# Optimization experiments

Hardware: AMD Instinct MI355X
Metric: run time of the kernel (lower is better)

## Reference

```python
"""Hybrid autoregressive decoder trunk of DEPTH layers with parallel head groups (Hymba-style).

Each layer:
  adaLN: (shift, scale, gate) x 2 = silu(c) @ W_ada + b_ada          c: (BATCH, D_MODEL)
  mixer sub-layer: h = RMSNorm(x) * (1 + scale_a) + shift_a
    one combined input projection h @ W_in, columns partitioned into
      GLA group  : q, k, v, output gate, low-rank decay input  (4 heads, dk=64, dv=128)
      MLA group  : q latent, kv latent, shared rotary key        (4 heads, nope=128, rope=64, v=128)
    GLA: gated linear attention with data-dependent diagonal decay, chunked (chunk 64), head RMSNorm + swish gate
    MLA: low-rank q / kv compression with latent RMSNorm, decoupled rotary key shared over heads,
         per-head QK RMSNorm, causal softmax attention swept in 128-query blocks
    concat [GLA heads | MLA heads] -> one output projection; x += gate_a * out
  channel sub-layer: h = RMSNorm(x) * (1 + scale_f) + shift_f; x += gate_f * (relu(h W1)^2 W2)
Inputs: x (BATCH, SEQ, D_MODEL) f32, c (BATCH, D_MODEL) f32, positions (BATCH, SEQ) int32,
        per-layer weights stacked on a leading DEPTH axis.
Output: (BATCH, SEQ, D_MODEL).
"""
import jax, jax.numpy as jnp
from jax import lax

D_MODEL = 1024
BATCH = 4
SEQ = 8192
DEPTH = 2

GLA_HEADS = 4
GLA_DK = 64
GLA_DV = 128
GLA_GATE_RANK = 16
GLA_TAU = 16.0
GLA_CHUNK = 64
MLA_HEADS = 4
MLA_NOPE = 128
MLA_ROPE = 64
MLA_V = 128
MLA_Q_RANK = 256
MLA_KV_RANK = 128
ROPE_THETA = 10000.0
ATTN_BLOCK = 128
D_GLA = GLA_HEADS * GLA_DV
D_MLA = MLA_HEADS * MLA_V
D_MIX = D_GLA + D_MLA
D_FF = 4 * D_MODEL
N_MOD = 6
RMS_EPS = 1e-6
IN_SIZES = (GLA_HEADS * GLA_DK, GLA_HEADS * GLA_DK, D_GLA, D_GLA, GLA_GATE_RANK,
            MLA_Q_RANK, MLA_KV_RANK, MLA_ROPE)
D_IN = sum(IN_SIZES)


def split_cols(t, sizes):
    idx = []
    acc = 0
    for s in sizes[:-1]:
        acc += s
        idx.append(acc)
    return jnp.split(t, idx, axis=-1)


def rms_norm(x, gain=None):
    xf = x.astype(jnp.float32)
    y = xf * lax.rsqrt(jnp.mean(xf * xf, axis=-1, keepdims=True) + RMS_EPS)
    if gain is not None:
        y = y * gain.astype(jnp.float32)
    return y.astype(x.dtype)


def rope_tables(positions):
    inv_freq = ROPE_THETA ** (-jnp.arange(0, MLA_ROPE, 2, dtype=jnp.float32) / MLA_ROPE)
    ang = positions.astype(jnp.float32)[..., None] * inv_freq
    return jnp.cos(ang), jnp.sin(ang)


def apply_rope(t, cos, sin):
    t = t.astype(jnp.float32)
    half = t.shape[-1] // 2
    t1, t2 = t[..., :half], t[..., half:]
    return jnp.concatenate([t1 * cos - t2 * sin, t2 * cos + t1 * sin], axis=-1)


def gla_chunked(q, k, v, log_a):
    """Causal gated linear attention. q, k, log_a: (B, S, H, dk); v: (B, S, H, dv).
    S_t = diag(alpha_t) S_{t-1} + k_t^T v_t ;  o_t = q_t S_t   (evaluated chunkwise)."""
    B, S, H, dk = q.shape
    dv = v.shape[-1]
    C = GLA_CHUNK
    N = S // C

    def to_chunks(t):
        return t.reshape(B, N, C, H, t.shape[-1]).transpose(1, 0, 3, 2, 4)

    causal = jnp.tril(jnp.ones((C, C), dtype=bool))

    def step(state, inp):
        qc, kc, vc, gc = inp
        b = jnp.cumsum(gc, axis=2)
        o_inter = jnp.einsum('bhcd,bhde->bhce', qc * jnp.exp(b), state)
        diff = b[:, :, :, None, :] - b[:, :, None, :, :]
        decay = jnp.exp(jnp.where(causal[:, :, None], diff, -jnp.inf))
        attn = jnp.sum(qc[:, :, :, None, :] * kc[:, :, None, :, :] * decay, axis=-1)
        o_intra = jnp.einsum('bhij,bhje->bhie', attn, vc)
        b_last = b[:, :, -1:, :]
        k_dec = kc * jnp.exp(b_last - b)
        state = jnp.exp(b_last[:, :, 0, :])[..., None] * state + jnp.einsum('bhcd,bhce->bhde', k_dec, vc)
        return state, o_inter + o_intra

    state0 = jnp.zeros((B, H, dk, dv), dtype=jnp.float32)
    _, o = lax.scan(step, state0, (to_chunks(q), to_chunks(k), to_chunks(v), to_chunks(log_a)))
    return o.transpose(1, 0, 3, 2, 4).reshape(B, S, H, dv)


def mla_attention(q_nope, q_pe, k_nope, k_pe, v):
    """Causal softmax attention over 128-query blocks.
    q_nope (B,S,H,NOPE), q_pe (B,S,H,ROPE), k_nope (B,S,H,NOPE), k_pe (B,S,ROPE) shared, v (B,S,H,V)."""
    B, S, H, _ = q_nope.shape
    NB = S // ATTN_BLOCK
    scale = (MLA_NOPE + MLA_ROPE) ** -0.5
    key_idx = jnp.arange(S)

    def blocks(t):
        return t.reshape(B, NB, ATTN_BLOCK, *t.shape[2:]).swapaxes(0, 1)

    def one_block(args):
        qn, qp, blk = args
        s = (jnp.einsum('bqhd,bkhd->bhqk', qn, k_nope).astype(jnp.float32)
             + jnp.einsum('bqhr,bkr->bhqk', qp, k_pe).astype(jnp.float32)) * scale
        q_idx = blk * ATTN_BLOCK + jnp.arange(ATTN_BLOCK)
        mask = key_idx[None, :] <= q_idx[:, None]
        p = jax.nn.softmax(jnp.where(mask, s, -jnp.inf), axis=-1)
        return jnp.einsum('bhqk,bkhe->bqhe', p.astype(v.dtype), v)

    out = lax.map(one_block, (blocks(q_nope), blocks(q_pe), jnp.arange(NB)))
    return out.swapaxes(0, 1).reshape(B, S, H, v.shape[-1])


def hybrid_mixer(h, cos, sin, w_in, w_gate_up, b_gate, gla_out_norm, q_a_norm, w_q_up,
                 kv_a_norm, w_kv_up, q_norm_nope, k_norm_nope, q_norm_rope, k_norm_rope, w_out):
    B, S, _ = h.shape
    proj = h @ w_in
    g_q, g_k, g_v, g_o, g_a, m_q, m_kv, m_kpe = split_cols(proj, IN_SIZES)

    q = g_q.reshape(B, S, GLA_HEADS, GLA_DK).astype(jnp.float32) * (GLA_DK ** -0.5)
    k = g_k.reshape(B, S, GLA_HEADS, GLA_DK).astype(jnp.float32)
    v = g_v.reshape(B, S, GLA_HEADS, GLA_DV).astype(jnp.float32)
    log_a = jax.nn.log_sigmoid((g_a @ w_gate_up + b_gate).astype(jnp.float32)) / GLA_TAU
    log_a = log_a.reshape(B, S, GLA_HEADS, GLA_DK)
    o = gla_chunked(q, k, v, log_a)
    o = rms_norm(o, gla_out_norm) * jax.nn.silu(g_o.reshape(B, S, GLA_HEADS, GLA_DV).astype(jnp.float32))
    gla_out = o.reshape(B, S, D_GLA).astype(h.dtype)

    qh = (rms_norm(m_q, q_a_norm) @ w_q_up).reshape(B, S, MLA_HEADS, MLA_NOPE + MLA_ROPE)
    q_nope, q_pe = qh[..., :MLA_NOPE], qh[..., MLA_NOPE:]
    q_nope = rms_norm(q_nope, q_norm_nope)
    q_pe = apply_rope(rms_norm(q_pe, q_norm_rope), cos[:, :, None, :], sin[:, :, None, :])
    kv = (rms_norm(m_kv, kv_a_norm) @ w_kv_up).reshape(B, S, MLA_HEADS, MLA_NOPE + MLA_V)
    k_nope, mv = kv[..., :MLA_NOPE], kv[..., MLA_NOPE:]
    k_nope = rms_norm(k_nope, k_norm_nope)
    k_pe = apply_rope(rms_norm(m_kpe, k_norm_rope), cos, sin)
    mla_out = mla_attention(q_nope, q_pe, k_nope, k_pe, mv).reshape(B, S, D_MLA)

    mixed = jnp.concatenate([gla_out, mla_out.astype(gla_out.dtype)], axis=-1)
    return mixed @ w_out


def setup_inputs(seed: int = 0) -> dict:
    key = jax.random.key(seed)
    ks = jax.random.split(key, 24)
    f32 = jnp.float32

    def w(k, shape, fan_in):
        return jax.random.normal(k, shape, f32) * (fan_in ** -0.5)

    def gain(k, shape):
        return 1.0 + 0.02 * jax.random.normal(k, shape, f32)

    x = jax.random.normal(ks[0], (BATCH, SEQ, D_MODEL), f32)
    c = jax.random.normal(ks[1], (BATCH, D_MODEL), f32)
    offsets = jax.random.randint(ks[2], (BATCH, 1), 0, 1024, dtype=jnp.int32)
    positions = (offsets + jnp.arange(SEQ, dtype=jnp.int32)[None, :]).astype(jnp.int32)
    return {
        'x': x,
        'c': c,
        'positions': positions,
        'w_ada': w(ks[3], (DEPTH, D_MODEL, N_MOD * D_MODEL), D_MODEL),
        'b_ada': 0.02 * jax.random.normal(ks[4], (DEPTH, N_MOD * D_MODEL), f32),
        'w_in': w(ks[5], (DEPTH, D_MODEL, D_IN), D_MODEL),
        'w_gate_up': w(ks[6], (DEPTH, GLA_GATE_RANK, GLA_HEADS * GLA_DK), GLA_GATE_RANK),
        'b_gate': 0.1 * jax.random.normal(ks[7], (DEPTH, GLA_HEADS * GLA_DK), f32),
        'gla_out_norm': gain(ks[8], (DEPTH, GLA_DV)),
        'q_a_norm': gain(ks[9], (DEPTH, MLA_Q_RANK)),
        'w_q_up': w(ks[10], (DEPTH, MLA_Q_RANK, MLA_HEADS * (MLA_NOPE + MLA_ROPE)), MLA_Q_RANK),
        'kv_a_norm': gain(ks[11], (DEPTH, MLA_KV_RANK)),
        'w_kv_up': w(ks[12], (DEPTH, MLA_KV_RANK, MLA_HEADS * (MLA_NOPE + MLA_V)), MLA_KV_RANK),
        'q_norm_nope': gain(ks[13], (DEPTH, MLA_NOPE)),
        'k_norm_nope': gain(ks[14], (DEPTH, MLA_NOPE)),
        'q_norm_rope': gain(ks[15], (DEPTH, MLA_ROPE)),
        'k_norm_rope': gain(ks[16], (DEPTH, MLA_ROPE)),
        'w_out': w(ks[17], (DEPTH, D_MIX, D_MODEL), D_MIX),
        'w_mlp_up': w(ks[18], (DEPTH, D_MODEL, D_FF), D_MODEL),
        'w_mlp_down': w(ks[19], (DEPTH, D_FF, D_MODEL), D_FF),
    }


def reference(x, c, positions, w_ada, b_ada, w_in, w_gate_up, b_gate, gla_out_norm, q_a_norm,
              w_q_up, kv_a_norm, w_kv_up, q_norm_nope, k_norm_nope, q_norm_rope, k_norm_rope,
              w_out, w_mlp_up, w_mlp_down):
    cos, sin = rope_tables(positions)
    cond = jax.nn.silu(c)
    for l in range(DEPTH):
        mod = (cond @ w_ada[l] + b_ada[l])[:, None, :]
        shift_a, scale_a, gate_a, shift_f, scale_f, gate_f = jnp.split(mod, N_MOD, axis=-1)
        h = rms_norm(x) * (1.0 + scale_a) + shift_a
        mix = hybrid_mixer(h, cos, sin, w_in[l], w_gate_up[l], b_gate[l], gla_out_norm[l],
                           q_a_norm[l], w_q_up[l], kv_a_norm[l], w_kv_up[l], q_norm_nope[l],
                           k_norm_nope[l], q_norm_rope[l], k_norm_rope[l], w_out[l])
        x = x + gate_a * mix
        h = rms_norm(x) * (1.0 + scale_f) + shift_f
        x = x + gate_f * (jnp.square(jax.nn.relu(h @ w_mlp_up[l])) @ w_mlp_down[l])
    return x
```

## Files before the change

### kernel.hip

```cpp
#include <hip/hip_runtime.h>
#include <hip/hip_bf16.h>
#include <hip/hip_cooperative_groups.h>
#include <cstdio>
#include <cstdint>
#include <cmath>
namespace cg = cooperative_groups;
#define LAS __attribute__((address_space(3)))
__device__ __forceinline__ int opaque_tid() { int t = threadIdx.x; asm volatile("" : "+v"(t)); return t; }
__device__ __forceinline__ int opaque_int(int v) { asm volatile("" : "+s"(v)); return v; }
namespace pg8 {
#define PG8_LAS __attribute__((address_space(3)))
typedef unsigned short bf16_t;
typedef short bf16x8 __attribute__((ext_vector_type(8)));
typedef float f32x4 __attribute__((ext_vector_type(4)));
typedef unsigned u32x4 __attribute__((ext_vector_type(4)));
constexpr int BM = 256, BK = 64, HALF = 128, HTB = HALF * BK * 2  , STAGE_BYTES = 8 * HTB, NXCD = 8, WGM = 8;

__host__ __device__ __forceinline__ int lds_byte(int r, int c) { const int st = (r >> 4) * 2 + (c >> 5), rr = r & 15, cc = c & 31, ob = rr * 64 + cc * 2; return st * 1024 + (ob ^ (((ob >> 9) & 1) << 5)); }
__host__ __device__ __forceinline__ void stage_rc(int b, int& R, int& C) { const int st = b / 1024, sb = b % 1024, swz = sb ^ (((sb >> 9) & 1) << 5); R = (st >> 1) * 16 + swz / 64; C = (st & 1) * 32 + (swz % 64) / 2; }
__host__ __device__ __forceinline__ int perm32(int rho) { const int n = rho >> 4, i = rho & 15; return 8 * (i >> 2) + 4 * n + (i & 3); }

struct Unit { int pm, pn; };
struct Gemm { const bf16_t* A; const bf16_t* Bt; int M, N, K; };

struct StaticOrder {
    int nM, nN, nwg, G, c;
    __host__ __device__ void init(int M, int N, int G_, int c_) { nM = M / BM; nN = N / BM; nwg = nM * nN; G = G_; c = c_; }
    __host__ __device__ bool next(int i, Unit& u) const {
        const long L = (long)i * G + c; if (L >= nwg) return false;
        int wgid = (int)L; { const int q = nwg / NXCD, r = nwg % NXCD, xcd = wgid % NXCD, off = wgid / NXCD; wgid = (xcd < r ? xcd * (q + 1) : r * (q + 1) + (xcd - r) * q) + off; }
        const int nig = WGM * nN, gid = wgid / nig, fm = gid * WGM, gsz = (nM - fm) < WGM ? (nM - fm) : WGM;
        u.pm = fm + ((wgid % nig) % gsz); u.pn = (wgid % nig) / gsz; return true;
    }
    __device__ __forceinline__ void a_ready(const Unit&) const {}
    __device__ __forceinline__ void done(const Unit&) const {}
};

__device__ __forceinline__ unsigned cvt_pk_bf16(float lo, float hi) { unsigned r; asm volatile("v_cvt_pk_bf16_f32 %0, %1, %2" : "=v"(r) : "v"(lo), "v"(hi)); return r; }
typedef float f32x2 __attribute__((ext_vector_type(2)));
__device__ __forceinline__ f32x2 gelu_pk(f32x2 v) {
    const f32x2 av = __builtin_elementwise_abs(v), d = av * 0.2316418882f + 1.0f;
    f32x2 t; t.x = __builtin_amdgcn_rcpf(d.x); t.y = __builtin_amdgcn_rcpf(d.y);
    f32x2 q = t * 0.5307027145f + (-0.7265760135f); q = q * t + 0.7107068705f; q = q * t + (-0.142248368f); q = q * t + 0.127414796f; q = q * t;
    const f32x2 s = (v * v) * (-0.72134752044f);
    f32x2 e; e.x = __builtin_amdgcn_exp2f(s.x); e.y = __builtin_amdgcn_exp2f(s.y);
    const f32x2 m = v * (q * e), r = v - m;
    f32x2 o; o.x = v.x < 0.f ? m.x : r.x; o.y = v.y < 0.f ? m.y : r.y; return o;
}

template <int ACT  > struct EpiBf16 {
    static constexpr bool PERM = true, AFTER_DRAIN = false; static_assert(ACT == 0 || ACT == 1 || ACT == 2, "EpiBf16: ACT is 0 (none), 1 (gelu_pk) or 2 (relu squared)");
    bf16_t* O; int ldc; const float* bias; int split_cols; size_t split_stride; float scale0; const float* rowss = nullptr; int bstride = 0;
    __device__ __forceinline__ void operator()(const f32x4 (&acc)[2][2][4][2], const Unit& u, int wr, int wc, int fr, int fq) const {
        const int row0 = u.pm * BM + wr * 64 + fr; int colt = u.pn * BM; bf16_t* base = O;
        float sc = 1.f; if (split_cols) { const int t = colt / split_cols; base += (size_t)t * split_stride; colt -= t * split_cols; if (t == 0) sc = scale0; }
        const int col0 = colt + wc * 32 + 8 * fq, bcol0 = u.pn * BM + wc * 32 + 8 * fq;
        const float* bias = this->bias ? this->bias + (size_t)(u.pm >> 5) * bstride : nullptr;
        f32x4 bv[2][2];
#pragma unroll
        for (int bj = 0; bj < 2; ++bj)
#pragma unroll
            for (int n = 0; n < 2; ++n) bv[bj][n] = bias ? *(const f32x4*)(bias + bcol0 + bj * HALF + 4 * n) : (f32x4){0.f, 0.f, 0.f, 0.f};
#pragma unroll
        for (int ai = 0; ai < 2; ++ai)
#pragma unroll
            for (int m = 0; m < 4; ++m) { bf16_t* rowp = base + (size_t)(row0 + ai * HALF + m * 16) * ldc + col0;
                const float rs = rowss ? __builtin_amdgcn_rsqf(rowss[row0 + ai * HALF + m * 16] * (1.0f / 1024.0f) + 1e-6f) : 1.0f;
#pragma unroll
                for (int bj = 0; bj < 2; ++bj) { f32x4 v0 = acc[ai][bj][m][0] * rs + bv[bj][0], v1 = acc[ai][bj][m][1] * rs + bv[bj][1];
                    if (ACT == 1) { f32x2 a = gelu_pk((f32x2){v0[0], v0[1]}), b = gelu_pk((f32x2){v0[2], v0[3]}), c = gelu_pk((f32x2){v1[0], v1[1]}), d = gelu_pk((f32x2){v1[2], v1[3]});
                        v0 = (f32x4){a.x, a.y, b.x, b.y}; v1 = (f32x4){c.x, c.y, d.x, d.y}; }
                    if (ACT == 2) { v0 = __builtin_elementwise_max(v0, (f32x4){0.f, 0.f, 0.f, 0.f}); v1 = __builtin_elementwise_max(v1, (f32x4){0.f, 0.f, 0.f, 0.f}); v0 = v0 * v0; v1 = v1 * v1; }
                    v0 = v0 * sc; v1 = v1 * sc; u32x4 w; w.x = cvt_pk_bf16(v0[0], v0[1]); w.y = cvt_pk_bf16(v0[2], v0[3]); w.z = cvt_pk_bf16(v1[0], v1[1]); w.w = cvt_pk_bf16(v1[2], v1[3]);
                    *(u32x4*)(rowp + bj * HALF) = w; } }
    }
};
template <class Epi, class Sched, bool ALIGN_EPI = false, bool SP2 = false>
__device__ __forceinline__ void gemm_phase(PG8_LAS unsigned char* lds, const Gemm g, const Sched& S, const Epi& E) {
    const int tid = opaque_tid(), wid = __builtin_amdgcn_readfirstlane(tid >> 6), lane = tid & 63, wr = wid >> 2, wc = wid & 3, fr = lane & 15, fq = lane >> 4;
    const int K = g.K, nt = K / BK;
    unsigned voffA[2], voffB[2];
#pragma unroll
    for (int i = 0; i < 2; ++i) { int R, C; stage_rc(tid * 16 + i * 8192, R, C); const int Rb = Epi::PERM ? ((R & ~31) + perm32(R & 31)) : R;
        voffA[i] = (unsigned)(R * K + C) * 2u; voffB[i] = (unsigned)(Rb * K + C) * 2u; }
    const size_t kstep = (size_t)(BK * 2);
    const size_t hstep = (size_t)HALF * K * 2;
    const size_t tstep = 2 * hstep;
    const unsigned ldsw = (unsigned)wid * 1024u;
    const int aoff = lds_byte(wr * 64 + fr, fq * 8), boff = lds_byte(wc * 32 + fr, fq * 8);
#define PG8_SA(b, h) (((b) * 2 + (h)) * HTB)
#define PG8_SB(b, h) ((4 + (b) * 2 + (h)) * HTB)
#define PG8_STAGE(bufoff, gbase, voff) do { _Pragma("unroll") for (int _i = 0; _i < 2; ++_i) \
        __builtin_amdgcn_global_load_lds((const unsigned*)((const char*)(gbase) + (voff)[_i]), (PG8_LAS unsigned*)(lds + (bufoff) + ldsw + _i * 8192), 16, 0, 0); } while (0)
#define PG8_LDA(dst, b, h) do { _Pragma("unroll") for (int m = 0; m < 4; ++m) _Pragma("unroll") for (int k = 0; k < 2; ++k) dst[m][k] = *(const PG8_LAS bf16x8*)(lds + PG8_SA(b, h) + aoff + m * 2048 + k * 1024); } while (0)
#define PG8_LDB(dst, b, h) do { _Pragma("unroll") for (int n = 0; n < 2; ++n) _Pragma("unroll") for (int k = 0; k < 2; ++k) dst[n][k] = *(const PG8_LAS bf16x8*)(lds + PG8_SB(b, h) + boff + n * 2048 + k * 1024); } while (0)
#define PG8_MMA(ai, bj, At, Bt) do { __builtin_amdgcn_s_setprio(1); _Pragma("unroll") for (int m = 0; m < 4; ++m) _Pragma("unroll") for (int n = 0; n < 2; ++n) _Pragma("unroll") for (int k = 0; k < 2; ++k) \
        acc[ai][bj][m][n] = __builtin_amdgcn_mfma_f32_16x16x32_bf16(Bt[n][k], At[m][k], acc[ai][bj][m][n], 0, 0, 0); __builtin_amdgcn_s_setprio(0); } while (0)
#define PG8_WAIT_V(n) asm volatile("s_waitcnt vmcnt(" #n ")" ::: "memory")
#define PG8_WAIT_L(n) asm volatile("s_waitcnt lgkmcnt(" #n ")" ::: "memory")
#define PG8_BAR __builtin_amdgcn_s_barrier()
#define PG8_SCHED __builtin_amdgcn_sched_barrier(0)
    Unit cur, nxt; int ui = 0;
    if (!S.next(0, cur)) return;
    f32x4 acc[2][2][4][2];
#pragma unroll
    for (int a = 0; a < 2; ++a)
#pragma unroll
        for (int b = 0; b < 2; ++b)
#pragma unroll
            for (int m = 0; m < 4; ++m)
#pragma unroll
                for (int n = 0; n < 2; ++n) acc[a][b][m][n] = (f32x4){0.f, 0.f, 0.f, 0.f};
    bf16x8 At[4][2], B0[2][2], B1[2][2];
    const char* cA = (const char*)g.A + (size_t)cur.pm * tstep; const char* cB = (const char*)g.Bt + (size_t)cur.pn * tstep;
    S.a_ready(cur);
    if constexpr (SP2) {
        PG8_STAGE(PG8_SB(0, 0), cB, voffB); PG8_STAGE(PG8_SB(0, 1), cB + hstep, voffB); PG8_STAGE(PG8_SA(0, 0), cA, voffA); PG8_STAGE(PG8_SA(0, 1), cA + hstep, voffA);
        if (wr == 1) PG8_BAR;
        PG8_WAIT_V(2); PG8_BAR;
        PG8_STAGE(PG8_SB(1, 0), cB + kstep, voffB); PG8_STAGE(PG8_SA(1, 0), cA + kstep, voffA); PG8_STAGE(PG8_SB(1, 1), cB + hstep + kstep, voffB);
        PG8_WAIT_V(6); PG8_BAR;
    } else {
        PG8_STAGE(PG8_SB(0, 0), cB, voffB); PG8_STAGE(PG8_SA(0, 0), cA, voffA); PG8_STAGE(PG8_SB(0, 1), cB + hstep, voffB); PG8_STAGE(PG8_SA(0, 1), cA + hstep, voffA);
        if (wr == 1) PG8_BAR;
        PG8_WAIT_V(4); PG8_BAR;
        PG8_STAGE(PG8_SB(1, 0), cB + kstep, voffB); PG8_STAGE(PG8_SA(1, 0), cA + kstep, voffA); PG8_STAGE(PG8_SB(1, 1), cB + hstep + kstep, voffB);
        PG8_WAIT_V(6); PG8_BAR;
    }
    for (;;) {
        const bool has_next = S.next(ui + 1, nxt);
        const char* nA = has_next ? (const char*)g.A + (size_t)nxt.pm * tstep : cA; const char* nB = has_next ? (const char*)g.Bt + (size_t)nxt.pn * tstep : cB;
        for (int t = 0; t < nt; t += 2) {
            const bool last = (t == nt - 2);
            const char* a1 = cA + (size_t)(t + 1) * kstep;
            const char* a2 = last ? nA : cA + (size_t)(t + 2) * kstep; const char* b2 = last ? nB : cB + (size_t)(t + 2) * kstep;
            const char* a3 = a2 + kstep; const char* b3 = b2 + kstep;
            if (last && has_next) S.a_ready(nxt);
            if constexpr (SP2) {
            PG8_LDB(B0, 0, 0); PG8_LDB(B1, 0, 1); PG8_SCHED; PG8_LDA(At, 0, 0); PG8_STAGE(PG8_SA(1, 1), a1 + hstep, voffA);
            PG8_WAIT_V(8); PG8_WAIT_L(0); PG8_BAR; PG8_MMA(0, 0, At, B0); PG8_MMA(0, 1, At, B1); PG8_BAR; PG8_SCHED;
            PG8_LDA(At, 0, 1); PG8_STAGE(PG8_SB(0, 0), b2, voffB); PG8_STAGE(PG8_SB(0, 1), b2 + hstep, voffB); PG8_STAGE(PG8_SA(0, 0), a2, voffA);
            PG8_WAIT_V(8); PG8_WAIT_L(0); PG8_BAR; PG8_MMA(1, 0, At, B0); PG8_MMA(1, 1, At, B1); PG8_BAR; PG8_SCHED;
            PG8_LDB(B0, 1, 0); PG8_LDB(B1, 1, 1); PG8_SCHED; PG8_LDA(At, 1, 0); PG8_STAGE(PG8_SA(0, 1), a2 + hstep, voffA);
            PG8_WAIT_V(8); PG8_WAIT_L(0); PG8_BAR; PG8_MMA(0, 0, At, B0); PG8_MMA(0, 1, At, B1); PG8_BAR; PG8_SCHED;
            PG8_LDA(At, 1, 1); PG8_STAGE(PG8_SB(1, 0), b3, voffB); PG8_STAGE(PG8_SB(1, 1), b3 + hstep, voffB); PG8_STAGE(PG8_SA(1, 0), a3, voffA);
            PG8_WAIT_V(8); PG8_WAIT_L(0); PG8_BAR; PG8_MMA(1, 0, At, B0); PG8_MMA(1, 1, At, B1); PG8_BAR; PG8_SCHED;
            } else {
            PG8_LDB(B0, 0, 0); PG8_SCHED; PG8_LDA(At, 0, 0); PG8_STAGE(PG8_SA(1, 1), a1 + hstep, voffA);
            PG8_WAIT_L(8); PG8_BAR; PG8_WAIT_L(0); PG8_MMA(0, 0, At, B0); PG8_BAR; PG8_SCHED;
            PG8_LDB(B1, 0, 1); PG8_STAGE(PG8_SB(0, 0), b2, voffB);
            PG8_BAR; PG8_WAIT_L(0); PG8_MMA(0, 1, At, B1); PG8_BAR;
            PG8_LDA(At, 0, 1); PG8_STAGE(PG8_SA(0, 0), a2, voffA);
            PG8_BAR; PG8_WAIT_L(0); PG8_MMA(1, 0, At, B0); PG8_BAR; PG8_SCHED;
            PG8_STAGE(PG8_SB(0, 1), b2 + hstep, voffB);
            PG8_WAIT_V(6); PG8_BAR; PG8_MMA(1, 1, At, B1); PG8_BAR;
            PG8_LDB(B0, 1, 0); PG8_SCHED; PG8_LDA(At, 1, 0); PG8_STAGE(PG8_SA(0, 1), a2 + hstep, voffA);
            PG8_WAIT_L(8); PG8_BAR; PG8_WAIT_L(0); PG8_MMA(0, 0, At, B0); PG8_BAR; PG8_SCHED;
            PG8_LDB(B1, 1, 1); PG8_STAGE(PG8_SB(1, 0), b3, voffB);
            PG8_BAR; PG8_WAIT_L(0); PG8_MMA(0, 1, At, B1); PG8_BAR;
            PG8_LDA(At, 1, 1); PG8_STAGE(PG8_SA(1, 0), a3, voffA);
            PG8_BAR; PG8_WAIT_L(0); PG8_MMA(1, 0, At, B0); PG8_BAR; PG8_SCHED;
            PG8_STAGE(PG8_SB(1, 1), b3 + hstep, voffB);
            PG8_WAIT_V(6); PG8_BAR; PG8_MMA(1, 1, At, B1); PG8_BAR;
            }
        }
        if constexpr (ALIGN_EPI) { if (wr == 0) PG8_BAR; }
        if constexpr (!Epi::AFTER_DRAIN) { E(acc, cur, wr, wc, fr, fq); S.done(cur); }
        if (!has_next) break;
#pragma unroll
        for (int a = 0; a < 2; ++a)
#pragma unroll
            for (int b = 0; b < 2; ++b)
#pragma unroll
                for (int m = 0; m < 4; ++m)
#pragma unroll
                    for (int n = 0; n < 2; ++n) acc[a][b][m][n] = (f32x4){0.f, 0.f, 0.f, 0.f};
        cur = nxt; cA = nA; cB = nB; ++ui;
        if constexpr (ALIGN_EPI) { if (wr == 1) PG8_BAR; }
    }
    PG8_WAIT_V(0);
    if constexpr (!ALIGN_EPI) { if (wr == 0) PG8_BAR; }
    PG8_BAR;
    if constexpr (Epi::AFTER_DRAIN) { E.fused(acc, cur, wr, wc, fr, fq, lds, wid, lane); S.done(cur); }
#undef PG8_SA
#undef PG8_SB
#undef PG8_STAGE
#undef PG8_LDA
#undef PG8_LDB
#undef PG8_MMA
#undef PG8_WAIT_V
#undef PG8_WAIT_L
#undef PG8_BAR
#undef PG8_SCHED
}
typedef unsigned u32x2 __attribute__((ext_vector_type(2)));
constexpr float RMS_EPS_F = 1e-6f;
struct EpiResGate {
    static constexpr bool PERM = false, AFTER_DRAIN = false;
    const float* xin; float* xout; const float* gate;
    bf16_t* anext; const float* scale_next; float* rss_next;
    __device__ __forceinline__ void operator()(const f32x4 (&acc)[2][2][4][2], const Unit& u, int wr_, int wc_, int fr_, int fq_) const {
        int tx = threadIdx.x; asm volatile("" : "+v"(tx));
        const int fr = tx & 15, fq = (tx >> 4) & 3, wc = (tx >> 6) & 3, wr = tx >> 8;
        const int b = u.pm >> 5;
        const int col0 = u.pn * BM + wc * 32 + 4 * fq;
        const float* gp = gate + (size_t)b * 6144 + col0;
        f32x4 gv[2][2], sv[2][2];
#pragma unroll
        for (int bj = 0; bj < 2; ++bj)
#pragma unroll
            for (int n = 0; n < 2; ++n) { gv[bj][n] = *(const f32x4*)(gp + bj * HALF + n * 16);
                sv[bj][n] = anext ? *(const f32x4*)(scale_next + (size_t)b * 6144 + col0 + bj * HALF + n * 16) + 1.0f : (f32x4){0.f, 0.f, 0.f, 0.f}; }
#pragma unroll
        for (int ai = 0; ai < 2; ++ai)
#pragma unroll
            for (int m = 0; m < 4; ++m) { int row = u.pm * BM + ai * HALF + wr * 64 + m * 16 + fr; asm volatile("" : "+v"(row));
                const size_t off = (size_t)row * 1024 + col0; float ss = 0.f;
#pragma unroll
                for (int bj = 0; bj < 2; ++bj)
#pragma unroll
                    for (int n = 0; n < 2; ++n) { const f32x4 xi = *(const f32x4*)(xin + off + bj * HALF + n * 16);
                        const f32x4 xn = xi + gv[bj][n] * acc[ai][bj][m][n];
                        *(f32x4*)(xout + off + bj * HALF + n * 16) = xn;
                        if (anext) { ss += (xn[0] * xn[0] + xn[1] * xn[1]) + (xn[2] * xn[2] + xn[3] * xn[3]);
                            const f32x4 an = xn * sv[bj][n]; u32x2 w; w.x = cvt_pk_bf16(an[0], an[1]); w.y = cvt_pk_bf16(an[2], an[3]);
                            *(u32x2*)(anext + off + bj * HALF + n * 16) = w; } }
                if (anext) { ss += __shfl_xor(ss, 16); ss += __shfl_xor(ss, 32); if (fq == 0) atomicAdd(rss_next + row, ss); }
                asm volatile("" ::: "memory"); }
    }
};
struct EpiQN {
    static constexpr bool PERM = false, AFTER_DRAIN = false;
    bf16_t* Q; const float* gn_nope; PG8_LAS float* P;
    __device__ __forceinline__ void operator()(const f32x4 (&acc)[2][2][4][2], const Unit& u, int wr_, int wc_, int fr_, int fq_) const {
        int tx = threadIdx.x; asm volatile("" : "+v"(tx));
        const int fr = tx & 15, fq = (tx >> 4) & 3, wc = (tx >> 6) & 3, wr = tx >> 8;
        const int b = u.pm >> 5, s0 = (u.pm & 31) * BM;
#pragma unroll
            for (int ai = 0; ai < 2; ++ai)
#pragma unroll
                for (int m = 0; m < 4; ++m)
#pragma unroll
                    for (int bj = 0; bj < 2; ++bj) { float s = 0.f;
#pragma unroll
                        for (int n = 0; n < 2; ++n) { const f32x4 x = acc[ai][bj][m][n]; s += (x[0] * x[0] + x[1] * x[1]) + (x[2] * x[2] + x[3] * x[3]); }
                        s += __shfl_xor(s, 16); s += __shfl_xor(s, 32);
                        if (fq == 0) P[((ai * HALF + wr * 64 + m * 16 + fr) * 2 + bj) * 4 + wc] = s; }
            asm volatile("s_waitcnt lgkmcnt(0)" ::: "memory"); __builtin_amdgcn_s_barrier(); asm volatile("" ::: "memory");
#pragma unroll
            for (int ai = 0; ai < 2; ++ai)
#pragma unroll
                for (int m = 0; m < 4; ++m) { int rl = ai * HALF + wr * 64 + m * 16 + fr; asm volatile("" : "+v"(rl));
#pragma unroll
                    for (int bj = 0; bj < 2; ++bj) { const f32x4 pp = *(const PG8_LAS f32x4*)(P + (rl * 2 + bj) * 4);
                        const float rr = 1.0f / sqrtf(((pp[0] + pp[1]) + (pp[2] + pp[3])) * (1.0f / 128.0f) + RMS_EPS_F);
                        const int head = 2 * u.pn + bj;
                        const unsigned qoff = (unsigned)(((b * 4 + head) * 8192 + s0 + rl) * 192 + wc * 32 + 4 * fq);
#pragma unroll
                        for (int n = 0; n < 2; ++n) { const f32x4 g = *(const f32x4*)(gn_nope + wc * 32 + n * 16 + 4 * fq);
                            const f32x4 v = acc[ai][bj][m][n] * rr * g; u32x2 w; w.x = cvt_pk_bf16(v[0], v[1]); w.y = cvt_pk_bf16(v[2], v[3]);
                            *(u32x2*)(Q + qoff + n * 16) = w; } }
                    asm volatile("" ::: "memory"); }
    }
};
struct EpiQR {
    static constexpr bool PERM = false, AFTER_DRAIN = false;
    bf16_t* Q; const float* gn_rope; const float* cosT; const float* sinT;
    __device__ __forceinline__ void operator()(const f32x4 (&acc)[2][2][4][2], const Unit& u, int wr_, int wc_, int fr_, int fq_) const {
        int tx = threadIdx.x; asm volatile("" : "+v"(tx));
        const int fr = tx & 15, fq = (tx >> 4) & 3, wc = (tx >> 6) & 3, wr = tx >> 8;
        const int b = u.pm >> 5, s0 = (u.pm & 31) * BM;
#pragma unroll
            for (int ai = 0; ai < 2; ++ai)
#pragma unroll
                for (int m = 0; m < 4; ++m) { int rl = ai * HALF + wr * 64 + m * 16 + fr; asm volatile("" : "+v"(rl)); float s = 0.f;
#pragma unroll
                    for (int bj = 0; bj < 2; ++bj)
#pragma unroll
                        for (int n = 0; n < 2; ++n) { const f32x4 x = acc[ai][bj][m][n]; s += (x[0] * x[0] + x[1] * x[1]) + (x[2] * x[2] + x[3] * x[3]); }
                    s += __shfl_xor(s, 16); s += __shfl_xor(s, 32);
                    const float rr = 1.0f / sqrtf(s * (1.0f / 64.0f) + RMS_EPS_F);
                    const size_t t = (size_t)u.pm * BM + rl;
                    bf16_t* qrow = Q + ((size_t)(b * 4 + wc) * 8192 + s0 + rl) * 192 + 128;
#pragma unroll
                    for (int n = 0; n < 2; ++n) { const int j0 = n * 16 + 4 * fq;
                        const f32x4 c4 = *(const f32x4*)(cosT + t * 32 + j0), s4 = *(const f32x4*)(sinT + t * 32 + j0);
                        const f32x4 g1 = *(const f32x4*)(gn_rope + j0), g2 = *(const f32x4*)(gn_rope + 32 + j0);
                        const f32x4 y1 = acc[ai][0][m][n] * rr * g1, y2 = acc[ai][1][m][n] * rr * g2;
                        const f32x4 o1 = y1 * c4 - y2 * s4, o2 = y2 * c4 + y1 * s4;
                        u32x2 w1, w2; w1.x = cvt_pk_bf16(o1[0], o1[1]); w1.y = cvt_pk_bf16(o1[2], o1[3]); w2.x = cvt_pk_bf16(o2[0], o2[1]); w2.y = cvt_pk_bf16(o2[2], o2[3]);
                        *(u32x2*)(qrow + j0) = w1; *(u32x2*)(qrow + 32 + j0) = w2; }
                    asm volatile("" ::: "memory"); }
    }
};
struct EpiKV {
    static constexpr bool PERM = false, AFTER_DRAIN = false;
    bf16_t* Kb; bf16_t* Vb; const float* gn_k; PG8_LAS float* P;
    __device__ __forceinline__ void operator()(const f32x4 (&acc)[2][2][4][2], const Unit& u, int wr_, int wc_, int fr_, int fq_) const {
        int tx = threadIdx.x; asm volatile("" : "+v"(tx));
        const int fr = tx & 15, fq = (tx >> 4) & 3, wc = (tx >> 6) & 3, wr = tx >> 8;
        const int b = u.pm >> 5, s0 = (u.pm & 31) * BM;
#pragma unroll
        for (int ai = 0; ai < 2; ++ai)
#pragma unroll
            for (int m = 0; m < 4; ++m) { float s = 0.f;
#pragma unroll
                for (int n = 0; n < 2; ++n) { const f32x4 x = acc[ai][0][m][n]; s += (x[0] * x[0] + x[1] * x[1]) + (x[2] * x[2] + x[3] * x[3]); }
                s += __shfl_xor(s, 16); s += __shfl_xor(s, 32);
                if (fq == 0) P[(ai * HALF + wr * 64 + m * 16 + fr) * 4 + wc] = s; }
        asm volatile("s_waitcnt lgkmcnt(0)" ::: "memory"); __builtin_amdgcn_s_barrier(); asm volatile("" ::: "memory");
#pragma unroll
        for (int ai = 0; ai < 2; ++ai)
#pragma unroll
            for (int m = 0; m < 4; ++m) { int rl = ai * HALF + wr * 64 + m * 16 + fr; asm volatile("" : "+v"(rl));
                const f32x4 pp = *(const PG8_LAS f32x4*)(P + rl * 4);
                const float rr = 1.0f / sqrtf(((pp[0] + pp[1]) + (pp[2] + pp[3])) * (1.0f / 128.0f) + RMS_EPS_F);
                const size_t tok = (size_t)(b * 4 + u.pn) * 8192 + s0 + rl;
                bf16_t* krow = Kb + tok * 192; bf16_t* vrow = Vb + tok * 128;
#pragma unroll
                for (int n = 0; n < 2; ++n) { const int d0 = wc * 32 + n * 16 + 4 * fq; const f32x4 g = *(const f32x4*)(gn_k + d0);
                    const f32x4 kx = acc[ai][0][m][n] * rr * g, vx = acc[ai][1][m][n];
                    u32x2 w1, w2; w1.x = cvt_pk_bf16(kx[0], kx[1]); w1.y = cvt_pk_bf16(kx[2], kx[3]); w2.x = cvt_pk_bf16(vx[0], vx[1]); w2.y = cvt_pk_bf16(vx[2], vx[3]);
                    *(u32x2*)(krow + d0) = w1; *(u32x2*)(vrow + d0) = w2; }
                asm volatile("" ::: "memory"); }
    }
};
}
namespace att {
using bf16 = __hip_bfloat16;
typedef short bf16x8 __attribute__((ext_vector_type(8)));
typedef short s16x4 __attribute__((ext_vector_type(4)));
typedef float f32x16 __attribute__((ext_vector_type(16)));
typedef float f32x4 __attribute__((ext_vector_type(4)));
typedef unsigned u32x4 __attribute__((ext_vector_type(4)));
constexpr int DQ = 192, DV = 128, LDO = 1024, SEQL = 8192;
constexpr float SCALE = 0.07216878364870322f;
constexpr float THR = 8.f;
constexpr int NW = 8, QBLK = 32, KVBLK = 64, QB = NW * QBLK;
constexpr int SHM_V = KVBLK * DV * 2, SHM_K = KVBLK * DQ * 2;
constexpr int KPITCH = DQ * 2;
constexpr int LDS_NEED = 2 * SHM_V + 2 * SHM_K + NW * 64 * 4;
#define KSWZ(row, colB) ((row) * 384 + ((colB) ^ (((row) & 7) << 4)))
#define SBAR() __builtin_amdgcn_sched_barrier(0)
__device__ __forceinline__ int v_st(int k, int c) { const int kk = (k & ~0xC) | ((k & 4) << 1) | ((k & 8) >> 1); return ((kk >> 3) * 4 + (c >> 5)) * 512 + ((kk & 7) * 32 + (c & 31)) * 2; }
__device__ __forceinline__ int v_rd_base(int lane) { return ((lane & 3) << 3) | (((lane >> 2) & 3) << 6) | (((lane >> 4) & 1) << 5) | (((lane >> 5) & 1) << 8); }
constexpr int v_rd_off(int d0, int ks, int half) { return d0 * 512 + ks * 4096 + half * 2048; }
__device__ __forceinline__ int crow(int r, int hi) { return (r & 3) + 8 * (r >> 2) + 4 * hi; }
__device__ __forceinline__ unsigned cvtpk(float lo, float hi) { unsigned r; asm volatile("v_cvt_pk_bf16_f32 %0, %1, %2" : "=v"(r) : "v"(lo), "v"(hi)); return r; }
__device__ __forceinline__ bf16x8 load8(const bf16* p) { return *reinterpret_cast<const bf16x8*>(p); }
__device__ __forceinline__ void mask_tile(f32x16& p0, f32x16& p1, int dq) {
    const float NEG = -__builtin_inff();
#pragma unroll
    for (int r = 0; r < 16; ++r) {
        const int c = (r & 3) + 8 * (r >> 2);
        if (dq - c < 0) p0[r] = NEG;
        if (dq - c - 32 < 0) p1[r] = NEG;
    }
}
__device__ __forceinline__ void partialSM(f32x16& p0, f32x16& p1, float& m_reg, float& mn, float& alpha) {
    float pmax = p0[0]; for (int r = 1; r < 16; ++r) pmax = fmaxf(pmax, p0[r]); for (int r = 0; r < 16; ++r) pmax = fmaxf(pmax, p1[r]);
    { auto rr = __builtin_amdgcn_permlane32_swap(__float_as_uint(pmax), __float_as_uint(pmax), false, false);
      pmax = fmaxf(__uint_as_float(rr[0]), __uint_as_float(rr[1])); }
    constexpr float C2 = 1.4426950408889634f * SCALE;
    if (__builtin_expect(__all((pmax - m_reg) * SCALE <= THR), 1)) { mn = m_reg; alpha = 1.f; }
    else { mn = fmaxf(m_reg, pmax); alpha = __builtin_amdgcn_exp2f((m_reg - mn) * C2); m_reg = mn; }
    const float mnL = -mn * C2;
    for (int r = 0; r < 16; ++r) p0[r] = fmaf(p0[r], C2, mnL); for (int r = 0; r < 16; ++r) p1[r] = fmaf(p1[r], C2, mnL);
    for (int r = 0; r < 16; ++r) p0[r] = __builtin_amdgcn_exp2f(p0[r]);
}
__device__ __forceinline__ void finishSM(f32x16& p0, f32x16& p1, float alpha, float& l_reg, bf16x8& pa0, bf16x8& pa1, bf16x8& pa2, bf16x8& pa3) {
    for (int r = 0; r < 16; ++r) p1[r] = __builtin_amdgcn_exp2f(p1[r]);
    float ps = 0; for (int r = 0; r < 16; ++r) ps += p0[r]; for (int r = 0; r < 16; ++r) ps += p1[r];
    { auto rr = __builtin_amdgcn_permlane32_swap(__float_as_uint(ps), __float_as_uint(ps), false, false);
      ps = __uint_as_float(rr[0]) + __uint_as_float(rr[1]); }
    l_reg = l_reg * alpha + ps;
#define PK4(P, B_, OUT) do { unsigned a0 = cvtpk(P[B_+0], P[B_+1]), a1 = cvtpk(P[B_+2], P[B_+3]);                          \
        unsigned b0 = cvtpk(P[B_+4], P[B_+5]), b1 = cvtpk(P[B_+6], P[B_+7]);                                             \
        auto r0 = __builtin_amdgcn_permlane32_swap(a0, b0, false, false); auto r1 = __builtin_amdgcn_permlane32_swap(a1, b1, false, false); \
        u32x4 w = {r0[0], r1[0], r0[1], r1[1]}; OUT = *reinterpret_cast<bf16x8*>(&w); } while (0)
    PK4(p0, 0, pa0); PK4(p0, 8, pa1); PK4(p1, 0, pa2); PK4(p1, 8, pa3);
#undef PK4
}
template <int KB>
__device__ __forceinline__ void qkt(f32x16& p0, f32x16& p1, const char* K_lds, int r32, int hi, const bf16x8* qr) {
    p0 = f32x16{}; p1 = f32x16{};
    const char* kb[4];
#pragma unroll
    for (int dd = 0; dd < 4; ++dd) kb[dd] = K_lds + KB * SHM_K + KSWZ(r32, (dd * 16 + hi * 8) * 2);
#pragma unroll
    for (int d0 = 0; d0 < 12; ++d0) { const char* a = kb[d0 & 3] + (d0 >> 2) * 128;
        bf16x8 b0 = *reinterpret_cast<const bf16x8*>(a);
        bf16x8 b1 = *reinterpret_cast<const bf16x8*>(a + 32 * KPITCH);
        p0 = __builtin_amdgcn_mfma_f32_32x32x16_bf16(b0, qr[d0], p0, 0, 0, 0);
        p1 = __builtin_amdgcn_mfma_f32_32x32x16_bf16(b1, qr[d0], p1, 0, 0, 0); }
}
template <int VB>
__device__ __forceinline__ void pv_tile(f32x16* o, int vb0, bf16x8 pa0, bf16x8 pa1, bf16x8 pa2, bf16x8 pa3) {
#define TRRD(dst, off) asm volatile("ds_read_b64_tr_b16 %0, %1 offset:%2" : "=&v"(dst) : "v"(vb0), "i"(off) : "memory")
#define PV_D0(d0) do { s16x4 l0, l1, l2, l3, h0, h1, h2, h3; constexpr int b_ = VB * SHM_V + v_rd_off(d0, 0, 0);     \
        TRRD(l0, b_); TRRD(h0, b_ + 2048); TRRD(l1, b_ + 4096); TRRD(h1, b_ + 6144); TRRD(l2, b_ + 8192); TRRD(h2, b_ + 10240); TRRD(l3, b_ + 12288); TRRD(h3, b_ + 14336); \
        asm volatile("s_waitcnt lgkmcnt(0)" ::: "memory"); SBAR();   \
        o[d0] = __builtin_amdgcn_mfma_f32_32x32x16_bf16(pa0, (bf16x8){l0[0], l0[1], l0[2], l0[3], h0[0], h0[1], h0[2], h0[3]}, o[d0], 0, 0, 0);   \
        o[d0] = __builtin_amdgcn_mfma_f32_32x32x16_bf16(pa1, (bf16x8){l1[0], l1[1], l1[2], l1[3], h1[0], h1[1], h1[2], h1[3]}, o[d0], 0, 0, 0);   \
        o[d0] = __builtin_amdgcn_mfma_f32_32x32x16_bf16(pa2, (bf16x8){l2[0], l2[1], l2[2], l2[3], h2[0], h2[1], h2[2], h2[3]}, o[d0], 0, 0, 0);   \
        o[d0] = __builtin_amdgcn_mfma_f32_32x32x16_bf16(pa3, (bf16x8){l3[0], l3[1], l3[2], l3[3], h3[0], h3[1], h3[2], h3[3]}, o[d0], 0, 0, 0); } while (0)
    PV_D0(0); PV_D0(1); PV_D0(2); PV_D0(3);
#undef PV_D0
#undef TRRD
}
struct BlockRef { const bf16* Q; const bf16* K; const bf16* V; bf16* O; int P0; };
struct Stage { bf16x8 st_v0, st_v1, st_k0, st_k1, st_k2; };
#define VMW() asm volatile("s_waitcnt vmcnt(0)" ::: "memory")
#define SLOAD_H(Kp, Vp, k0) do { const bf16* vt_ = (Vp) + (size_t)(k0) * DV; const bf16* kt_ = (Kp) + (size_t)(k0) * DQ;     \
                         S.st_v0 = load8(vt_ + voff); S.st_v1 = load8(vt_ + voff + 32 * DV);              \
                         S.st_k0 = load8(kt_ + koff); S.st_k1 = load8(kt_ + koff + 64); S.st_k2 = load8(kt_ + koff + 128); } while (0)
#define SWRITE_HK(bf) do { *(bf16x8*)(K_lds + (bf) * SHM_K + kws) = S.st_k0; *(bf16x8*)(K_lds + (bf) * SHM_K + kws + 128) = S.st_k1; *(bf16x8*)(K_lds + (bf) * SHM_K + kws + 256) = S.st_k2; } while (0)
#define SWRITE_HV(bf) do { *(bf16x8*)(V_lds + (bf) * SHM_V + vst0) = S.st_v0; *(bf16x8*)(V_lds + (bf) * SHM_V + vst1) = S.st_v1; } while (0)
#define SWRITE_H(bf) do { SWRITE_HV(bf); SWRITE_HK(bf); } while (0)
__device__ __forceinline__ void attn_block(const BlockRef& cur, char* lds) {
    const int tid = opaque_tid(), wid = __builtin_amdgcn_readfirstlane(tid >> 6), lane = tid & 63, r32 = lane & 31, hi = lane >> 5;
    const int NT = cur.P0 / KVBLK + QB / KVBLK;
    const int qlo = cur.P0 + wid * QBLK, qm = qlo + r32 - 4 * hi;
    char* V_lds = lds; char* K_lds = lds + 2 * SHM_V;
    float* ws = (float*)(lds + 2 * SHM_V + 2 * SHM_K) + wid * 64; float* li_l = ws, * al_l = ws + 32;
    float m_reg = -1e30f, l_reg = 0; f32x16 o[4] = {};
    const int sr = tid >> 4, sc = (tid & 15) * 8, vst0 = v_st(sr, sc), vst1 = v_st(32 + sr, sc);
    const int kr = tid >> 3, kc = tid & 7, kws = KSWZ(kr, kc * 16);
    const unsigned voff = (unsigned)(sr * DV + sc), koff = (unsigned)(kr * DQ + kc * 8);
    const int vb0 = (int)(uintptr_t)V_lds + v_rd_base(lane);
    const bf16* Kh = cur.K; const bf16* Vh = cur.V;
    Stage S; bf16x8 qr[12];
#pragma unroll
    for (int d0 = 0; d0 < 12; ++d0) qr[d0] = load8(cur.Q + (size_t)(wid * QBLK + r32) * DQ + d0 * 16 + hi * 8);
    SLOAD_H(Kh, Vh, 0); VMW(); SWRITE_H(0);
    __syncthreads();
#define RESC(a) do { if (__any((a) < 1.f)) { if (hi == 0) al_l[r32] = (a); asm volatile("s_waitcnt lgkmcnt(0)" ::: "memory");              \
                     for (int d_ = 0; d_ < 4; ++d_) for (int r = 0; r < 16; ++r) o[d_][r] *= al_l[crow(r, hi)]; } } while (0)
#define KBASE(t) ((t) * KVBLK)
#define MASKT(P0_, P1_, t) do { const int kb_ = KBASE(t); if (kb_ + KVBLK - 1 > qlo) mask_tile(P0_, P1_, qm - kb_); } while (0)
    f32x16 p0, p1; float mn, al; bf16x8 pa0, pa1, pa2, pa3;
#define STEP(t, BUF) do {                                                                                                     \
        qkt<BUF>(p0, p1, K_lds, r32, hi, qr); SBAR();                                                                         \
        if ((t) + 1 < NT) { SLOAD_H(Kh, Vh, KBASE((t) + 1)); SBAR(); }                                                        \
        MASKT(p0, p1, (t)); partialSM(p0, p1, m_reg, mn, al);                                                                 \
        RESC(al);                                                                                                             \
        finishSM(p0, p1, al, l_reg, pa0, pa1, pa2, pa3); SBAR();                                                              \
        pv_tile<BUF>(o, vb0, pa0, pa1, pa2, pa3); SBAR();                                                                     \
        if ((t) + 1 < NT) { VMW(); SWRITE_H(1 - BUF); }                                                                       \
        __syncthreads(); } while (0)
    for (int t = 0; t < NT; t += 2) { STEP(t, 0); STEP(t + 1, 1); }
    if (hi == 0) li_l[r32] = l_reg; asm volatile("s_waitcnt lgkmcnt(0)" ::: "memory");
    float rli[16];
#pragma unroll
    for (int r = 0; r < 16; ++r) rli[r] = __builtin_amdgcn_rcpf(li_l[crow(r, hi)]);
    bf16* Ow = cur.O + (size_t)(wid * QBLK) * LDO;
#pragma unroll
    for (int r = 0; r < 16; ++r) { const int orow = crow(r, hi);
#pragma unroll
        for (int d0 = 0; d0 < 4; ++d0) { const float v = o[d0][r] * rli[r];
            const float vn = __shfl_xor(v, 1);
            if ((r32 & 1) == 0) *(unsigned*)(Ow + (size_t)orow * LDO + d0 * 32 + r32) = cvtpk(v, vn); } }
    __syncthreads();
#undef RESC
#undef KBASE
#undef MASKT
#undef STEP
}
#undef VMW
#undef SLOAD_H
#undef SWRITE_HK
#undef SWRITE_HV
#undef SWRITE_H
struct Item { int bh, qb0, qb1; };
__device__ __forceinline__ Item decode(int L) { Item it; const int xcd = L & 7, k = L >> 3; it.bh = (k >> 4) * 8 + xcd; const int x = k & 15; it.qb0 = x; it.qb1 = 31 - x; return it; }
__device__ __forceinline__ BlockRef mkref(const Item& it, int pass, const bf16* Q, const bf16* K, const bf16* V, bf16* mixed) {
    const int qb = pass ? it.qb1 : it.qb0; BlockRef r;
    r.Q = Q + ((size_t)it.bh * SEQL + (size_t)qb * QB) * DQ; r.K = K + (size_t)it.bh * SEQL * DQ; r.V = V + (size_t)it.bh * SEQL * DV;
    r.O = mixed + ((size_t)(it.bh >> 2) * SEQL + (size_t)qb * QB) * LDO + 512 + (it.bh & 3) * 128; r.P0 = qb * QB;
    return r;
}
__device__ __forceinline__ void attn_phase(char* lds, const bf16* Q, const bf16* K, const bf16* V, bf16* mixed) {
    for (int L = blockIdx.x; L < 256; L += gridDim.x) {
        const Item it = decode(L);
        attn_block(mkref(it, 0, Q, K, V, mixed), lds);
        attn_block(mkref(it, 1, Q, K, V, mixed), lds);
    }
}
#undef KSWZ
#undef SBAR
}
namespace mk {
typedef unsigned short bf16_t;
typedef short bf16x8 __attribute__((ext_vector_type(8)));
typedef float f32x4 __attribute__((ext_vector_type(4)));
typedef float f32x2 __attribute__((ext_vector_type(2)));
typedef float f32x16 __attribute__((ext_vector_type(16)));
typedef unsigned u32x2 __attribute__((ext_vector_type(2)));
typedef unsigned u32x4 __attribute__((ext_vector_type(4)));
constexpr int NB = 4, SEQ = 8192, T = NB * SEQ, DM = 1024, DEPTH = 2, DFF = 4096, NIN = 2048, NMOD = 6 * DM;
constexpr float EPS = 1e-6f;
constexpr size_t MiB = 1u << 20;
constexpr size_t W_IN = 0, W_Q = 4 * MiB, W_KV = W_Q + 384 * 1024, W_O = W_KV + 256 * 1024, W_1 = W_O + 2 * MiB, W_2 = W_1 + 8 * MiB, W_LAYER = 23 * MiB;
static_assert(W_2 + 8 * MiB <= W_LAYER, "weights");
constexpr size_t WS_W = 0, WS_MOD = 46 * MiB, WS_COS = 47 * MiB, WS_SIN = 51 * MiB, WS_HN = 55 * MiB, WS_QN = 119 * MiB, WS_KVN = 135 * MiB,
                 WS_GST = 143 * MiB, WS_GDV = 207 * MiB, WS_R = 208 * MiB, WS_BT = 464 * MiB, WS_RSS = 496 * MiB, WS_BIAS = 497 * MiB, WS_END = 498 * MiB;
constexpr size_t WS_BAR = WS_MOD + 512 * 1024;
constexpr size_t R_PROJ = 0, R_Q = 128 * MiB, R_K = 176 * MiB, R_V = 224 * MiB;
constexpr int LDS_BYTES = 139264 + 64;
constexpr int MISC_OFF = 139264;
constexpr int EPI_OFF = 131072;

__device__ __forceinline__ float bf2f(unsigned short v) { return __uint_as_float((unsigned)v << 16); }
__device__ __forceinline__ unsigned f2bf(float f) { unsigned u = __float_as_uint(f); return (u + 0x7fffu + ((u >> 16) & 1u)) >> 16; }
__device__ __forceinline__ unsigned pk2(float lo, float hi) { return f2bf(lo) | (f2bf(hi) << 16); }
__device__ __forceinline__ float wave_sum(float v) {
#pragma unroll
    for (int o = 1; o < 64; o <<= 1) v += __shfl_xor(v, o);
    return v;
}
__device__ __forceinline__ float half_sum32(float v) {
#pragma unroll
    for (int o = 1; o < 32; o <<= 1) v += __shfl_xor(v, o);
    return v;
}
__device__ __forceinline__ int crow(int r, int hi) { return (r & 3) + 8 * (r >> 2) + 4 * hi; }

__device__ __forceinline__ int src_col(int map, int n) {
    if (map == 1) { if (n < 1536) return n; if (n < 1984) return n + 16; if (n < 2000) return n - 1984 + 1536; return -1; }
    if (map == 2) { if (n < 512) return (n >> 7) * 192 + (n & 127); const int c = n - 512, bj = c >> 7, hd = (c & 127) >> 5, w = c & 31; return hd * 192 + 128 + 32 * bj + w; }
    return n;
}
__device__ __forceinline__ void transpose_item(const float* W, int K, int N, int NP, bf16_t* WT, int map, LAS float* scr, int item, int lane) {
    const int nblk = NP / 32, kb = item / nblk, nb = item % nblk, k0 = 64 * kb, n0 = 32 * nb;
    const int sc = src_col(map, n0 + (lane & 31));
#pragma unroll 8
    for (int i = 0; i < 32; ++i) { const int kk = 2 * i + (lane >> 5); scr[kk * 33 + (lane & 31)] = sc >= 0 ? W[(size_t)(k0 + kk) * N + sc] : 0.f; }
    asm volatile("s_waitcnt lgkmcnt(0)" ::: "memory");
    const int c = lane & 7;
#pragma unroll
    for (int j = 0; j < 4; ++j) { const int n = (lane >> 3) + 8 * j; const LAS float* s = scr + (8 * c) * 33 + n;
        u32x4 o; o.x = pk2(s[0 * 33], s[1 * 33]); o.y = pk2(s[2 * 33], s[3 * 33]); o.z = pk2(s[4 * 33], s[5 * 33]); o.w = pk2(s[6 * 33], s[7 * 33]);
        *(u32x4*)(WT + (size_t)(n0 + n) * K + k0 + 8 * c) = o; }
    asm volatile("s_waitcnt lgkmcnt(0)" ::: "memory");
}
__device__ __forceinline__ void adaln_unit(int u, const float* c, const float* w_ada, const float* b_ada, float* mod, LAS float* lds) {
    const int tid = opaque_tid(), wave = tid >> 6, lane = tid & 63;
    const int l = u / 96, n0 = (u % 96) * 64;
    LAS float* sc = lds; LAS float* red = lds + 4096;
    for (int i = tid; i < 4096; i += 512) { const float v = c[i]; sc[i] = v / (1.0f + __expf(-v)); }
    __syncthreads();
    const float* wp = w_ada + (size_t)l * DM * NMOD + n0 + lane;
    float a0 = 0.f, a1 = 0.f, a2 = 0.f, a3 = 0.f;
#pragma unroll 8
    for (int k = wave * 128; k < wave * 128 + 128; ++k) { const float w = wp[(size_t)k * NMOD]; a0 += sc[k] * w; a1 += sc[1024 + k] * w; a2 += sc[2048 + k] * w; a3 += sc[3072 + k] * w; }
    red[(wave * 4 + 0) * 64 + lane] = a0; red[(wave * 4 + 1) * 64 + lane] = a1; red[(wave * 4 + 2) * 64 + lane] = a2; red[(wave * 4 + 3) * 64 + lane] = a3;
    __syncthreads();
    if (tid < 256) { const int b = tid >> 6; float s = b_ada[(size_t)l * NMOD + n0 + lane];
#pragma unroll
        for (int w = 0; w < 8; ++w) s += red[(w * 4 + b) * 64 + lane];
        mod[((size_t)l * 4 + b) * NMOD + n0 + lane] = s; }
    __syncthreads();
}
__device__ __forceinline__ void prenorm_rows(const float* xin, bf16_t* an, float* rss, const float* modl, int coff) {
    const int tid = opaque_tid(), lane = tid & 63, gw = blockIdx.x * 8 + (tid >> 6), NGW = gridDim.x * 8;
    for (int t = gw; t < T; t += NGW) {
        const f32x4* xr = (const f32x4*)(xin + (size_t)t * DM) + lane; f32x4 v[4]; float ss = 0.f;
#pragma unroll
        for (int j = 0; j < 4; ++j) { v[j] = xr[64 * j]; ss += (v[j][0] * v[j][0] + v[j][1] * v[j][1]) + (v[j][2] * v[j][2] + v[j][3] * v[j][3]); }
        ss = wave_sum(ss); if (lane == 0) rss[t] = ss;
        const float* mb = modl + (size_t)(t >> 13) * NMOD;
#pragma unroll
        for (int j = 0; j < 4; ++j) { const int col = 256 * j + 4 * lane;
            const f32x4 sc = *(const f32x4*)(mb + coff + col);
            const f32x4 h = v[j] * (sc + 1.0f);
            u32x2 w; w.x = pk2(h[0], h[1]); w.y = pk2(h[2], h[3]); *(u32x2*)(an + (size_t)t * DM + col) = w; }
    }
}
__device__ __forceinline__ void bias_rows(const bf16_t* Wt, int N, const float* modl, int soff, float* bias) {
    const int tid = opaque_tid(), lane = tid & 63, gw = blockIdx.x * 8 + (tid >> 6), NGW = gridDim.x * 8;
    for (int n = gw; n < N; n += NGW) {
        const u32x4 w0 = *(const u32x4*)(Wt + (size_t)n * 1024 + 16 * lane), w1 = *(const u32x4*)(Wt + (size_t)n * 1024 + 16 * lane + 8);
        float wf[16];
#pragma unroll
        for (int e2 = 0; e2 < 4; ++e2) { wf[2 * e2] = __uint_as_float(w0[e2] << 16); wf[2 * e2 + 1] = __uint_as_float(w0[e2] & 0xffff0000u);
                                         wf[8 + 2 * e2] = __uint_as_float(w1[e2] << 16); wf[8 + 2 * e2 + 1] = __uint_as_float(w1[e2] & 0xffff0000u); }
#pragma unroll
        for (int b = 0; b < 4; ++b) { const float* sp = modl + (size_t)b * NMOD + soff + 16 * lane; float s = 0.f;
#pragma unroll
            for (int q = 0; q < 4; ++q) { const f32x4 sv = *(const f32x4*)(sp + 4 * q); s += (sv[0] * wf[4 * q] + sv[1] * wf[4 * q + 1]) + (sv[2] * wf[4 * q + 2] + sv[3] * wf[4 * q + 3]); }
            s = wave_sum(s); if (lane == 0) bias[(size_t)b * N + n] = s; }
    }
}
__device__ __forceinline__ void prep_tokens(const bf16_t* proj, bf16_t* qn, bf16_t* kvn, bf16_t* Kb, const float* qa, const float* kva, const float* kr,
                                            const float* cosT, const float* sinT) {
    const int tid = opaque_tid(), lane = tid & 63, gw = blockIdx.x * 8 + (tid >> 6), NGW = gridDim.x * 8;
    for (int t = gw; t < T; t += NGW) {
        const bf16_t* pr = proj + (size_t)t * NIN;
        { const u32x2 w = *(const u32x2*)(pr + 1536 + 4 * lane);
          const float q0 = __uint_as_float(w.x << 16), q1 = __uint_as_float(w.x & 0xffff0000u), q2 = __uint_as_float(w.y << 16), q3 = __uint_as_float(w.y & 0xffff0000u);
          const float rr = 1.0f / sqrtf(wave_sum((q0 * q0 + q1 * q1) + (q2 * q2 + q3 * q3)) * (1.0f / 256.0f) + EPS);
          const f32x4 g = *(const f32x4*)(qa + 4 * lane);
          u32x2 o; o.x = pk2(q0 * rr * g[0], q1 * rr * g[1]); o.y = pk2(q2 * rr * g[2], q3 * rr * g[3]); *(u32x2*)(qn + (size_t)t * 256 + 4 * lane) = o; }
        { const unsigned w = *(const unsigned*)(pr + 1792 + 2 * lane);
          const float k0 = __uint_as_float(w << 16), k1 = __uint_as_float(w & 0xffff0000u);
          const float rr = 1.0f / sqrtf(wave_sum(k0 * k0 + k1 * k1) * (1.0f / 128.0f) + EPS);
          const f32x2 g = *(const f32x2*)(kva + 2 * lane);
          *(unsigned*)(kvn + (size_t)t * 128 + 2 * lane) = pk2(k0 * rr * g[0], k1 * rr * g[1]); }
        { float y = bf2f(pr[1920 + lane]);
          const float rr = 1.0f / sqrtf(wave_sum(y * y) * (1.0f / 64.0f) + EPS);
          y = y * rr * kr[lane];
          const float pn = __shfl_xor(y, 32); const int j = lane & 31;
          const float c = cosT[(size_t)t * 32 + j], s = sinT[(size_t)t * 32 + j];
          const float o = lane < 32 ? y * c - pn * s : y * c + pn * s;
          const bf16_t ob = (bf16_t)f2bf(o); const int b = t >> 13, sp = t & 8191;
#pragma unroll
          for (int h = 0; h < 4; ++h) Kb[((size_t)(b * 4 + h) * SEQ + sp) * 192 + 128 + lane] = ob; }
    }
}
__device__ __forceinline__ void gla_pass_a(LAS float* ldsf, const bf16_t* proj, const float* wgu, const float* bg, float* Btab, float* Gst, float* Gdv) {
    const int tid = opaque_tid(), lane = tid & 63, r = lane & 31, hh = lane >> 5, wv = tid >> 6, gw = blockIdx.x * 8 + wv, NGW = gridDim.x * 8;
    LAS float* Bw = ldsf + wv * 4096;
    for (int u = gw; u < 16 * 128 * 2; u += NGW) { const int item = u >> 1, dkb = u & 1;
        const int bh = item >> 7, n = item & 127, b = bh >> 2, h = bh & 3; const size_t row0 = (size_t)b * SEQ + (size_t)n * 64;
        const int dk = 32 * dkb + r;
        float bl;
        { float w[16];
#pragma unroll
          for (int q = 0; q < 16; ++q) w[q] = wgu[q * 256 + h * 64 + dk];
          const float bias = bg[h * 64 + dk];
          float loc[32]; float a = 0.f;
#pragma unroll
          for (int t0 = 0; t0 < 32; t0 += 8) { u32x4 g0[8], g1[8];
#pragma unroll
              for (int i = 0; i < 8; ++i) { const bf16_t* ga = proj + (row0 + 32 * hh + t0 + i) * NIN + 1984; g0[i] = *(const u32x4*)ga; g1[i] = *(const u32x4*)(ga + 8); }
#pragma unroll
              for (int i = 0; i < 8; ++i) { float x = bias;
#pragma unroll
                  for (int e2 = 0; e2 < 4; ++e2) { x += __uint_as_float(g0[i][e2] << 16) * w[2 * e2] + __uint_as_float(g0[i][e2] & 0xffff0000u) * w[2 * e2 + 1];
                                                   x += __uint_as_float(g1[i][e2] << 16) * w[8 + 2 * e2] + __uint_as_float(g1[i][e2] & 0xffff0000u) * w[8 + 2 * e2 + 1]; }
                  a += (fminf(x, 0.f) - __logf(1.0f + __expf(-fabsf(x)))) * (1.0f / 16.0f);
                  loc[t0 + i] = a; } }
          const float tot0 = __shfl(a, r);
          const float off = hh ? tot0 : 0.f;
#pragma unroll
          for (int t = 0; t < 32; ++t) { const float v = loc[t] + off; Bw[(32 * hh + t) * 33 + r] = v; Btab[(row0 + 32 * hh + t) * 256 + h * 64 + dk] = v; }
          asm volatile("s_waitcnt lgkmcnt(0)" ::: "memory");
          bl = Bw[63 * 33 + r]; }
        f32x16 acc[4] = {};
#pragma unroll
        for (int ks = 0; ks < 4; ++ks) { bf16x8 bv;
#pragma unroll
            for (int j = 0; j < 8; ++j) { const int t = 16 * ks + 8 * hh + j;
                bv[j] = (short)f2bf(bf2f(proj[(row0 + t) * NIN + 256 + h * 64 + dk]) * __expf(bl - Bw[t * 33 + r])); }
#pragma unroll
            for (int dvb = 0; dvb < 4; ++dvb) { bf16x8 av;
#pragma unroll
                for (int j = 0; j < 8; ++j) { const int t = 16 * ks + 8 * hh + j; av[j] = (short)proj[(row0 + t) * NIN + 512 + h * 128 + 32 * dvb + r]; }
                acc[dvb] = __builtin_amdgcn_mfma_f32_32x32x16_bf16(av, bv, acc[dvb], 0, 0, 0); } }
#pragma unroll
        for (int dvb = 0; dvb < 4; ++dvb) { float* go = Gst + ((size_t)item * 128 + 32 * dvb) * 64 + dk;
#pragma unroll
            for (int i = 0; i < 16; ++i) go[(size_t)crow(i, hh) * 64] = acc[dvb][i]; }
        if (hh == 0) Gdv[(size_t)item * 64 + dk] = __expf(bl);
        asm volatile("s_waitcnt lgkmcnt(0)" ::: "memory");
    }
}
__device__ __forceinline__ void gla_scan(float* Gst, const float* Gdv) {
    const int gt = blockIdx.x * 512 + opaque_tid(), GT = gridDim.x * 512;
    for (int e = gt; e < 16 * 8192; e += GT) { const int bh = e >> 13, idx = e & 8191, dk = idx & 63;
        float* base = Gst + (size_t)bh * 128 * 8192 + idx; const float* dvp = Gdv + (size_t)bh * 128 * 64 + dk;
        float s = 0.f;
        for (int n0 = 0; n0 < 128; n0 += 16) { float u[16], dd[16];
#pragma unroll
            for (int i = 0; i < 16; ++i) { u[i] = base[(size_t)(n0 + i) * 8192]; dd[i] = dvp[(n0 + i) * 64]; }
#pragma unroll
            for (int i = 0; i < 16; ++i) { base[(size_t)(n0 + i) * 8192] = s; s = dd[i] * s + u[i]; } }
    }
}
__device__ __forceinline__ void gla_pass_c(const bf16_t* proj, const float* Btab, const float* Gst, const float* gout, bf16_t* mixed) {
    const int tid = opaque_tid(), lane = tid & 63, r = lane & 31, hh = lane >> 5, gw = blockIdx.x * 8 + (tid >> 6), NGW = gridDim.x * 8;
    for (int u = gw; u < 16 * 128 * 2; u += NGW) { const int item = u >> 1, tb = __builtin_amdgcn_readfirstlane(u & 1);
        const int bh = item >> 7, n = item & 127, b = bh >> 2, h = bh & 3; const size_t row0 = (size_t)b * SEQ + (size_t)n * 64;
        const int tl = 32 * tb + r;
        bf16x8 qe[4];
        { const bf16_t* qp = proj + (row0 + tl) * NIN + h * 64; const float* bp = Btab + (row0 + tl) * 256 + h * 64;
#pragma unroll
          for (int ks = 0; ks < 4; ++ks) { const u32x4 qw = *(const u32x4*)(qp + 16 * ks + 8 * hh); const f32x4 b0 = *(const f32x4*)(bp + 16 * ks + 8 * hh), b1 = *(const f32x4*)(bp + 16 * ks + 8 * hh + 4);
              u32x4 w; w.x = pk2(__uint_as_float(qw[0] << 16) * 0.125f * __expf(b0[0]), __uint_as_float(qw[0] & 0xffff0000u) * 0.125f * __expf(b0[1]));
                       w.y = pk2(__uint_as_float(qw[1] << 16) * 0.125f * __expf(b0[2]), __uint_as_float(qw[1] & 0xffff0000u) * 0.125f * __expf(b0[3]));
                       w.z = pk2(__uint_as_float(qw[2] << 16) * 0.125f * __expf(b1[0]), __uint_as_float(qw[2] & 0xffff0000u) * 0.125f * __expf(b1[1]));
                       w.w = pk2(__uint_as_float(qw[3] << 16) * 0.125f * __expf(b1[2]), __uint_as_float(qw[3] & 0xffff0000u) * 0.125f * __expf(b1[3]));
              qe[ks] = __builtin_bit_cast(bf16x8, w); } }
        f32x16 o[4] = {};
#pragma unroll
        for (int dvb = 0; dvb < 4; ++dvb) { const float* sp = Gst + ((size_t)item * 128 + 32 * dvb + r) * 64;
#pragma unroll
          for (int ks = 0; ks < 4; ++ks) { const f32x4 s0 = *(const f32x4*)(sp + 16 * ks + 8 * hh), s1 = *(const f32x4*)(sp + 16 * ks + 8 * hh + 4);
              u32x4 sw; sw.x = pk2(s0[0], s0[1]); sw.y = pk2(s0[2], s0[3]); sw.z = pk2(s1[0], s1[1]); sw.w = pk2(s1[2], s1[3]);
              o[dvb] = __builtin_amdgcn_mfma_f32_32x32x16_bf16(qe[ks], __builtin_bit_cast(bf16x8, sw), o[dvb], 0, 0, 0); } }
        for (int sb = 0; sb <= tb; ++sb) {
            f32x16 x = {};
            const int sl = 32 * sb + r; const bf16_t* kp = proj + (row0 + sl) * NIN + 256 + h * 64; const float* bp = Btab + (row0 + sl) * 256 + h * 64;
#pragma unroll
            for (int ks = 0; ks < 4; ++ks) { const u32x4 kw = *(const u32x4*)(kp + 16 * ks + 8 * hh); const f32x4 b0 = *(const f32x4*)(bp + 16 * ks + 8 * hh), b1 = *(const f32x4*)(bp + 16 * ks + 8 * hh + 4);
                u32x4 w; w.x = pk2(__uint_as_float(kw[0] << 16) * __expf(-b0[0]), __uint_as_float(kw[0] & 0xffff0000u) * __expf(-b0[1]));
                         w.y = pk2(__uint_as_float(kw[1] << 16) * __expf(-b0[2]), __uint_as_float(kw[1] & 0xffff0000u) * __expf(-b0[3]));
                         w.z = pk2(__uint_as_float(kw[2] << 16) * __expf(-b1[0]), __uint_as_float(kw[2] & 0xffff0000u) * __expf(-b1[1]));
                         w.w = pk2(__uint_as_float(kw[3] << 16) * __expf(-b1[2]), __uint_as_float(kw[3] & 0xffff0000u) * __expf(-b1[3]));
                x = __builtin_amdgcn_mfma_f32_32x32x16_bf16(__builtin_bit_cast(bf16x8, w), qe[ks], x, 0, 0, 0); }
            if (sb == tb) {
#pragma unroll
                for (int i = 0; i < 16; ++i) if (crow(i, hh) > r) x[i] = 0.f; }
#pragma unroll
            for (int s2 = 0; s2 < 2; ++s2) { u32x4 xw; xw.x = pk2(x[8 * s2], x[8 * s2 + 1]); xw.y = pk2(x[8 * s2 + 2], x[8 * s2 + 3]); xw.z = pk2(x[8 * s2 + 4], x[8 * s2 + 5]); xw.w = pk2(x[8 * s2 + 6], x[8 * s2 + 7]);
#pragma unroll
                for (int dvb = 0; dvb < 4; ++dvb) { bf16x8 vb;
#pragma unroll
                    for (int j = 0; j < 8; ++j) { const int sk = 32 * sb + 16 * s2 + 8 * (j >> 2) + 4 * hh + (j & 3); vb[j] = (short)proj[(row0 + sk) * NIN + 512 + h * 128 + 32 * dvb + r]; }
                    o[dvb] = __builtin_amdgcn_mfma_f32_32x32x16_bf16(__builtin_bit_cast(bf16x8, xw), vb, o[dvb], 0, 0, 0); } } }
        float gn[4];
#pragma unroll
        for (int dvb = 0; dvb < 4; ++dvb) gn[dvb] = gout[32 * dvb + r];
#pragma unroll
        for (int i = 0; i < 16; ++i) { const int t = 32 * tb + crow(i, hh);
            const float tot = half_sum32((o[0][i] * o[0][i] + o[1][i] * o[1][i]) + (o[2][i] * o[2][i] + o[3][i] * o[3][i]));
            const float rr = __builtin_amdgcn_rsqf(tot * (1.0f / 128.0f) + EPS);
#pragma unroll
            for (int dvb = 0; dvb < 4; ++dvb) { const float g = bf2f(proj[(row0 + t) * NIN + 1024 + h * 128 + 32 * dvb + r]);
                const float val = o[dvb][i] * rr * gn[dvb] * (g * __builtin_amdgcn_rcpf(1.0f + __expf(-g)));
                mixed[(row0 + t) * DM + h * 128 + 32 * dvb + r] = (bf16_t)f2bf(val); } }
    }
}
}
#define XB_TMO      128
#define XB_XCNT(j)  (256  + 64 * (j))
#define XB_XSUB(j)  (1280 + 64 * (j))
#define XB_XGEN(j)  (2304 + 64 * (j))
#define XB_TOP      3328
#define XB_TOPGEN   3392
#define XCD_BAR_WORDS 3456
#define XB_SPIN_CAP (1u << 18)

__device__ __forceinline__ unsigned xb_ld(unsigned* p)              { return __hip_atomic_load(p, __ATOMIC_RELAXED, __HIP_MEMORY_SCOPE_AGENT); }
__device__ __forceinline__ unsigned xb_add(unsigned* p, unsigned v) { return __hip_atomic_fetch_add(p, v, __ATOMIC_RELAXED, __HIP_MEMORY_SCOPE_AGENT); }
__device__ __forceinline__ unsigned xb_xcc_id() { return (unsigned)__builtin_amdgcn_s_getreg((3 << 11) | 20) & 0xFu; }
#define XB_SPIN(cond, bar) do { unsigned _sp = 0; while (cond) { __builtin_amdgcn_s_sleep(1); \
    if ((++_sp & 255u) == 0u) { if (xb_ld(&(bar)[XB_TMO])) break; if (_sp > XB_SPIN_CAP) { atomicAdd(&(bar)[XB_TMO], 1u); break; } } } } while (0)

struct XcdBarrier {
    unsigned* bar; unsigned x;
    volatile LAS unsigned* st;
};

__device__ __forceinline__ XcdBarrier xcd_barrier_post(unsigned* bar, volatile LAS unsigned* st) {
    XcdBarrier b; b.bar = bar; b.x = xb_xcc_id(); b.st = st;
    if (threadIdx.x == 0) (void)xb_add(&bar[XB_XCNT(b.x)], 1u);
    return b;
}
__device__ __forceinline__ void xcd_barrier_complete(unsigned* bar, unsigned x, unsigned& nloc, unsigned& nx) {
    const unsigned G = gridDim.x * gridDim.y * gridDim.z;
    unsigned sum, cnt, mine, sp = 0u;
    for (;;) {
        sum = 0u; cnt = 0u; mine = 0u;
#pragma unroll
        for (unsigned j = 0; j < 16; ++j) { const unsigned c = xb_ld(&bar[XB_XCNT(j)]); sum += c; cnt += (c > 0u) ? 1u : 0u; mine = (j == x) ? c : mine; }
        if (sum == G) break;
        __builtin_amdgcn_s_sleep(1);
        if ((++sp & 255u) == 0u) { if (xb_ld(&bar[XB_TMO])) break; if (sp > XB_SPIN_CAP) { atomicAdd(&bar[XB_TMO], 1u); break; } }
    }
    nloc = mine > 0u ? mine : 1u; nx = cnt > 0u ? cnt : 1u;
}

__device__ __forceinline__ void xcd_barrier(const XcdBarrier& b) {
    asm volatile("s_waitcnt vmcnt(0)" ::: "memory");
    __syncthreads();
    if (threadIdx.x == 0) {
        unsigned* bar = b.bar;
        __builtin_amdgcn_s_waitcnt(0);
        unsigned nloc = b.st[0], nx = b.st[1];
        if (nloc == 0u) { xcd_barrier_complete(bar, b.x, nloc, nx); b.st[0] = nloc; b.st[1] = nx; }
        const unsigned old = xb_add(&bar[XB_XSUB(b.x)], 1u);
        const unsigned gen = old / nloc;
        if (old + 1u == (gen + 1u) * nloc) {
            __builtin_amdgcn_fence(__ATOMIC_RELEASE, "agent");
            asm volatile("s_waitcnt vmcnt(0)" ::: "memory");
            const unsigned og = xb_add(&bar[XB_TOP], 1u);
            const unsigned tg = og / nx;
            if (og + 1u == (tg + 1u) * nx) xb_add(&bar[XB_TOPGEN], 1u);
            else XB_SPIN(xb_ld(&bar[XB_TOPGEN]) == tg, bar);
            __builtin_amdgcn_fence(__ATOMIC_ACQUIRE, "agent");
            xb_add(&bar[XB_XGEN(b.x)], 1u);
            asm volatile("s_waitcnt vmcnt(0)" ::: "memory");
        } else {
            XB_SPIN(xb_ld(&bar[XB_XGEN(b.x)]) == gen, bar);
            __builtin_amdgcn_fence(__ATOMIC_ACQUIRE, "agent");
            asm volatile("s_waitcnt vmcnt(0)" ::: "memory");
        }
    }
    __syncthreads();
}
#ifndef PHM
#define PHM 0xffff
#endif
#ifndef REP
#define REP 0
#endif
#ifndef USE_XB
#define USE_XB 1
#endif
#if USE_XB
#define GSYNC() xcd_barrier(xbar)
#else
#define GSYNC() grid.sync()
#endif
#if REP
#define REPEAT(k) _Pragma("unroll 1") for (int rep_ = 0, nrep_ = opaque_int((((REP) >> (k)) & 1) + 1); rep_ < nrep_; ++rep_)
#else
#define REPEAT(k)
#endif
struct Args { const float* in[20]; float* out; unsigned char* ws; float inv_freq[32]; };
__global__ void __launch_bounds__(512, 2) mega_fwd(Args a) {
    using namespace mk;
    extern __shared__ __attribute__((aligned(16))) unsigned char lds[];
    cg::grid_group grid = cg::this_grid();
    const int tid = opaque_tid(), lane = tid & 63, wave = __builtin_amdgcn_readfirstlane(tid >> 6);
    const int G = gridDim.x;
    PG8_LAS unsigned char* ldsl = (PG8_LAS unsigned char*)lds;
    LAS float* ldsf = (LAS float*)lds;
    unsigned char* ws = a.ws;
    const float* x_in = a.in[0]; const float* c_in = a.in[1]; const int* pos = (const int*)a.in[2];
    const float* w_ada = a.in[3]; const float* b_ada = a.in[4];
    float* mod = (float*)(ws + WS_MOD); float* cosT = (float*)(ws + WS_COS); float* sinT = (float*)(ws + WS_SIN);
    bf16_t* HN = (bf16_t*)(ws + WS_HN); bf16_t* QN = (bf16_t*)(ws + WS_QN); bf16_t* KVN = (bf16_t*)(ws + WS_KVN);
    float* GST = (float*)(ws + WS_GST); float* GDV = (float*)(ws + WS_GDV); float* BT = (float*)(ws + WS_BT);
    bf16_t* PROJ = (bf16_t*)(ws + WS_R + R_PROJ); bf16_t* QB_ = (bf16_t*)(ws + WS_R + R_Q); bf16_t* KB_ = (bf16_t*)(ws + WS_R + R_K); bf16_t* VB_ = (bf16_t*)(ws + WS_R + R_V);
    bf16_t* HB = (bf16_t*)(ws + WS_R);
    float* xout = a.out;
    float* RSS = (float*)(ws + WS_RSS); float* BIAS = (float*)(ws + WS_BIAS); bf16_t* AN1 = (bf16_t*)(ws + WS_GST);
#if USE_XB
    volatile LAS unsigned* MISC = (volatile LAS unsigned*)(ldsl + MISC_OFF);
    if (tid < 16) MISC[tid] = 0u;
    __syncthreads();
    const XcdBarrier xbar = xcd_barrier_post((unsigned*)(ws + WS_BAR), MISC);
#endif

#if (PHM >> 0) & 1
    for (int u = blockIdx.x; u < 192; u += G) adaln_unit(u, c_in, w_ada, b_ada, mod, ldsf);
    __syncthreads();
    { const int gt = blockIdx.x * 512 + tid, GT = G * 512;
      for (int e = gt; e < T * 32; e += GT) { const int t = e >> 5, j = e & 31;
          const float ang = (float)pos[t] * a.inv_freq[j];
          const double turns = (double)ang * 0.15915494309189535; const float fr = (float)(turns - rint(turns)) * 6.283185307179586f;
          cosT[e] = cosf(fr); sinT[e] = sinf(fr); } }
    { float* rz = (float*)(ws + WS_RSS) + T; const int gt = blockIdx.x * 512 + tid, GT = G * 512; for (int e = gt; e < 3 * T; e += GT) rz[e] = 0.f; }
    { LAS float* scr = (LAS float*)(ldsl + wave * 16384);
      const int gw = blockIdx.x * 8 + wave, NGW = G * 8;
      constexpr int I_IN = 16 * 64, I_Q = 4 * 24, I_KV = 2 * 32, I_O = 16 * 32, I_1 = 16 * 128, I_2 = 64 * 32, I_L = I_IN + I_Q + I_KV + I_O + I_1 + I_2;
      for (int it = gw; it < DEPTH * I_L; it += NGW) { const int l = it / I_L; int r = it % I_L; unsigned char* wl = ws + WS_W + (size_t)l * W_LAYER;
          if (r < I_IN) { transpose_item(a.in[5] + (size_t)l * 1024 * 2000, 1024, 2000, 2048, (bf16_t*)(wl + W_IN), 1, scr, r, lane); continue; } r -= I_IN;
          if (r < I_Q) { transpose_item(a.in[10] + (size_t)l * 256 * 768, 256, 768, 768, (bf16_t*)(wl + W_Q), 2, scr, r, lane); continue; } r -= I_Q;
          if (r < I_KV) { transpose_item(a.in[12] + (size_t)l * 128 * 1024, 128, 1024, 1024, (bf16_t*)(wl + W_KV), 0, scr, r, lane); continue; } r -= I_KV;
          if (r < I_O) { transpose_item(a.in[17] + (size_t)l * 1024 * 1024, 1024, 1024, 1024, (bf16_t*)(wl + W_O), 0, scr, r, lane); continue; } r -= I_O;
          if (r < I_1) { transpose_item(a.in[18] + (size_t)l * 1024 * 4096, 1024, 4096, 4096, (bf16_t*)(wl + W_1), 0, scr, r, lane); continue; } r -= I_1;
          transpose_item(a.in[19] + (size_t)l * 4096 * 1024, 4096, 1024, 1024, (bf16_t*)(wl + W_2), 0, scr, r, lane); } }
#endif
    grid.sync();
    prenorm_rows(x_in, HN, RSS, mod, 1024);
    for (int l = 0; l < DEPTH; ++l) { unsigned char* wl = ws + WS_W + (size_t)l * W_LAYER; const float* modl = mod + (size_t)l * 4 * NMOD;
        bias_rows((const bf16_t*)(wl + W_IN), NIN, modl, 0, BIAS + (size_t)l * 4 * NIN);
        bias_rows((const bf16_t*)(wl + W_1), DFF, modl, 3072, BIAS + 2 * 4 * NIN + (size_t)l * 4 * DFF); }
    GSYNC();

#pragma unroll 1
    for (int l = 0; l < DEPTH; ++l) {
        const float* modl = mod + (size_t)l * 4 * NMOD;
        unsigned char* wl = ws + WS_W + (size_t)l * W_LAYER;
        const float* xin = l == 0 ? x_in : xout;
#if (PHM >> 2) & 1
        REPEAT(2) { pg8::Gemm g{HN, (const bf16_t*)(wl + W_IN), T, NIN, DM}; pg8::StaticOrder S; S.init(T, NIN, G, (int)blockIdx.x);
          pg8::EpiBf16<0> E{PROJ, NIN, BIAS + (size_t)l * 4 * NIN, 0, 0, 1.f, RSS + (size_t)(2 * l) * T, NIN};
          pg8::gemm_phase<pg8::EpiBf16<0>, pg8::StaticOrder, true, true>(ldsl, g, S, E); }
#endif
        GSYNC();
#if (PHM >> 3) & 1
        REPEAT(3) prep_tokens(PROJ, QN, KVN, KB_, a.in[9] + l * 256, a.in[11] + l * 128, a.in[16] + l * 64, cosT, sinT);
#endif
#if (PHM >> 4) & 1
        REPEAT(4) gla_pass_a(ldsf, PROJ, a.in[6] + (size_t)l * 16 * 256, a.in[7] + l * 256, BT, GST, GDV);
#endif
        GSYNC();
#if (PHM >> 5) & 1
        REPEAT(5) { int kq = 256; asm volatile("" : "+s"(kq));
          pg8::Gemm g{QN, (const bf16_t*)(wl + W_Q), T, 512, kq}; pg8::StaticOrder S; S.init(T, 512, G, (int)blockIdx.x);
          pg8::EpiQN E{QB_, a.in[13] + l * 128, (PG8_LAS float*)(ldsl + EPI_OFF)};
          pg8::gemm_phase<pg8::EpiQN, pg8::StaticOrder, true, true>(ldsl, g, S, E); }
#endif
#if (PHM >> 13) & 1
        REPEAT(5) { int kq = 256; asm volatile("" : "+s"(kq));
          pg8::Gemm g{QN, (const bf16_t*)(wl + W_Q) + 512 * 256, T, 256, kq}; pg8::StaticOrder S; S.init(T, 256, G, (int)blockIdx.x);
          pg8::EpiQR E{QB_, a.in[15] + l * 64, cosT, sinT};
          pg8::gemm_phase<pg8::EpiQR, pg8::StaticOrder, true, true>(ldsl, g, S, E); }
#endif
#if (PHM >> 6) & 1
        REPEAT(5) { int kk = 128; asm volatile("" : "+s"(kk));
          pg8::Gemm g{KVN, (const bf16_t*)(wl + W_KV), T, 1024, kk}; pg8::StaticOrder S; S.init(T, 1024, G, (int)blockIdx.x);
          pg8::EpiKV E{KB_, VB_, a.in[14] + l * 128, (PG8_LAS float*)(ldsl + EPI_OFF)};
          pg8::gemm_phase<pg8::EpiKV, pg8::StaticOrder, true, true>(ldsl, g, S, E); }
#endif
#if (PHM >> 7) & 1
        gla_scan(GST, GDV);
#endif
        GSYNC();
#if (PHM >> 8) & 1
        REPEAT(8) att::attn_phase((char*)lds, (const att::bf16*)QB_, (const att::bf16*)KB_, (const att::bf16*)VB_, (att::bf16*)HN);
#endif
        __syncthreads();
#if (PHM >> 9) & 1
        REPEAT(9) gla_pass_c(PROJ, BT, GST, a.in[8] + l * 128, HN);
#endif
        GSYNC();
#if (PHM >> 10) & 1
        { pg8::Gemm g{HN, (const bf16_t*)(wl + W_O), T, DM, DM}; pg8::StaticOrder S; S.init(T, DM, G, (int)blockIdx.x);
          pg8::EpiResGate E{xin, xout, modl + 2048, AN1, modl + 4096, RSS + (size_t)(2 * l + 1) * T};
          pg8::gemm_phase<pg8::EpiResGate, pg8::StaticOrder, true, true>(ldsl, g, S, E); }
#endif
        GSYNC();
#if (PHM >> 11) & 1
        REPEAT(11) { pg8::Gemm g{AN1, (const bf16_t*)(wl + W_1), T, DFF, DM}; pg8::StaticOrder S; S.init(T, DFF, G, (int)blockIdx.x);
          pg8::EpiBf16<2> E{HB, DFF, BIAS + 2 * 4 * NIN + (size_t)l * 4 * DFF, 0, 0, 1.f, RSS + (size_t)(2 * l + 1) * T, DFF};
          pg8::gemm_phase<pg8::EpiBf16<2>, pg8::StaticOrder, true, true>(ldsl, g, S, E); }
#endif
        GSYNC();
#if (PHM >> 12) & 1
        { pg8::Gemm g{HB, (const bf16_t*)(wl + W_2), T, DM, DFF}; pg8::StaticOrder S; S.init(T, DM, G, (int)blockIdx.x);
          const bool more = l + 1 < DEPTH;
          pg8::EpiResGate E{xout, xout, modl + 5120, more ? HN : nullptr, mod + (size_t)(l + 1) * 4 * NMOD + 1024, RSS + (size_t)(2 * l + 2) * T};
          pg8::gemm_phase<pg8::EpiResGate, pg8::StaticOrder, true, true>(ldsl, g, S, E); }
#endif
        if (l + 1 < DEPTH) GSYNC();
    }
}

extern "C" void kernel_launch(void* const* d_in, const int* in_sizes, int n_in, void* d_out, int out_size, void* d_ws, size_t ws_size, hipStream_t stream) {
    static int grid = 0;
    if (grid == 0) {
        if (n_in != 20 || out_size != mk::T * mk::DM || ws_size < mk::WS_END) { fprintf(stderr, "kernel_launch: unexpected shapes (n_in %d out %d ws %zu)\n", n_in, out_size, ws_size); grid = -1; return; }
        int dev = 0, cus = 0, per = 0;
        (void)hipGetDevice(&dev); (void)hipDeviceGetAttribute(&cus, hipDeviceAttributeMultiprocessorCount, dev);
        (void)hipFuncSetAttribute((const void*)mega_fwd, hipFuncAttributeMaxDynamicSharedMemorySize, mk::LDS_BYTES);
        if (hipOccupancyMaxActiveBlocksPerMultiprocessor(&per, (const void*)mega_fwd, 512, mk::LDS_BYTES) != hipSuccess || per < 1) per = 1;
        (void)hipGetLastError();
        grid = cus * per; if (grid > 256) grid = 256;
    }
    if (grid < 0) return;
    (void)hipMemsetAsync((unsigned char*)d_ws + mk::WS_BAR, 0, XCD_BAR_WORDS * sizeof(unsigned), stream);
    Args a{};
    for (int i = 0; i < 20; ++i) a.in[i] = (const float*)d_in[i];
    a.out = (float*)d_out; a.ws = (unsigned char*)d_ws;
    for (int j = 0; j < 32; ++j) a.inv_freq[j] = powf(10000.0f, -(float)(2 * j) / 64.0f);
    void* args[] = {&a};
    hipError_t e = hipLaunchCooperativeKernel((const void*)mega_fwd, dim3(grid), dim3(512), args, mk::LDS_BYTES, stream);
    if (e != hipSuccess) fprintf(stderr, "kernel_launch: cooperative launch failed: %s (grid %d)\n", hipGetErrorString(e), grid);
}
```

Measured before the change: 3.156 ms.

## Widen epilogue stores, DMA attention K/V tiles into LDS, fix grid size

GEMM epilogues switch to the permuted accumulator layout so each lane writes 16-byte packed bf16 stores instead of 8-byte ones. The attention block loads K/V tiles with global_load_lds into a triple-buffered LDS ring rather than staging through registers, and parks part of Q in LDS to free registers. The grid size becomes a compile-time constant of 256, letting strided loops use constant bounds, and several loops are unrolled or given restrict hints. The larger LDS footprint could lower occupancy, and a fixed grid breaks cooperative launch on devices that hold fewer workgroups.

Result: no change. 3.127 ms (-0.9%).

```diff
diff --git a/kernel.hip b/kernel.hip
--- a/kernel.hip
+++ b/kernel.hip
@@ -8,6 +8,7 @@
 #define LAS __attribute__((address_space(3)))
 __device__ __forceinline__ int opaque_tid() { int t = threadIdx.x; asm volatile("" : "+v"(t)); return t; }
 __device__ __forceinline__ int opaque_int(int v) { asm volatile("" : "+s"(v)); return v; }
+constexpr int GRID = 256;
 namespace pg8 {
 #define PG8_LAS __attribute__((address_space(3)))
 typedef unsigned short bf16_t;
@@ -196,41 +197,41 @@
 typedef unsigned u32x2 __attribute__((ext_vector_type(2)));
 constexpr float RMS_EPS_F = 1e-6f;
 struct EpiResGate {
-    static constexpr bool PERM = false, AFTER_DRAIN = false;
+    static constexpr bool PERM = true, AFTER_DRAIN = false;
     const float* xin; float* xout; const float* gate;
     bf16_t* anext; const float* scale_next; float* rss_next;
     __device__ __forceinline__ void operator()(const f32x4 (&acc)[2][2][4][2], const Unit& u, int wr_, int wc_, int fr_, int fq_) const {
         int tx = threadIdx.x; asm volatile("" : "+v"(tx));
         const int fr = tx & 15, fq = (tx >> 4) & 3, wc = (tx >> 6) & 3, wr = tx >> 8;
         const int b = u.pm >> 5;
-        const int col0 = u.pn * BM + wc * 32 + 4 * fq;
+        const int col0 = u.pn * BM + wc * 32 + 8 * fq;
         const float* gp = gate + (size_t)b * 6144 + col0;
         f32x4 gv[2][2], sv[2][2];
 #pragma unroll
         for (int bj = 0; bj < 2; ++bj)
 #pragma unroll
-            for (int n = 0; n < 2; ++n) { gv[bj][n] = *(const f32x4*)(gp + bj * HALF + n * 16);
-                sv[bj][n] = anext ? *(const f32x4*)(scale_next + (size_t)b * 6144 + col0 + bj * HALF + n * 16) + 1.0f : (f32x4){0.f, 0.f, 0.f, 0.f}; }
+            for (int n = 0; n < 2; ++n) { gv[bj][n] = *(const f32x4*)(gp + bj * HALF + n * 4);
+                sv[bj][n] = anext ? *(const f32x4*)(scale_next + (size_t)b * 6144 + col0 + bj * HALF + n * 4) + 1.0f : (f32x4){0.f, 0.f, 0.f, 0.f}; }
 #pragma unroll
         for (int ai = 0; ai < 2; ++ai)
 #pragma unroll
             for (int m = 0; m < 4; ++m) { int row = u.pm * BM + ai * HALF + wr * 64 + m * 16 + fr; asm volatile("" : "+v"(row));
                 const size_t off = (size_t)row * 1024 + col0; float ss = 0.f;
 #pragma unroll
-                for (int bj = 0; bj < 2; ++bj)
-#pragma unroll
-                    for (int n = 0; n < 2; ++n) { const f32x4 xi = *(const f32x4*)(xin + off + bj * HALF + n * 16);
+                for (int bj = 0; bj < 2; ++bj) { u32x4 w;
+#pragma unroll
+                    for (int n = 0; n < 2; ++n) { const f32x4 xi = *(const f32x4*)(xin + off + bj * HALF + n * 4);
                         const f32x4 xn = xi + gv[bj][n] * acc[ai][bj][m][n];
-                        *(f32x4*)(xout + off + bj * HALF + n * 16) = xn;
+                        *(f32x4*)(xout + off + bj * HALF + n * 4) = xn;
                         if (anext) { ss += (xn[0] * xn[0] + xn[1] * xn[1]) + (xn[2] * xn[2] + xn[3] * xn[3]);
-                            const f32x4 an = xn * sv[bj][n]; u32x2 w; w.x = cvt_pk_bf16(an[0], an[1]); w.y = cvt_pk_bf16(an[2], an[3]);
-                            *(u32x2*)(anext + off + bj * HALF + n * 16) = w; } }
+                            const f32x4 an = xn * sv[bj][n]; w[2 * n] = cvt_pk_bf16(an[0], an[1]); w[2 * n + 1] = cvt_pk_bf16(an[2], an[3]); } }
+                    if (anext) *(u32x4*)(anext + off + bj * HALF) = w; }
                 if (anext) { ss += __shfl_xor(ss, 16); ss += __shfl_xor(ss, 32); if (fq == 0) atomicAdd(rss_next + row, ss); }
                 asm volatile("" ::: "memory"); }
     }
 };
 struct EpiQN {
-    static constexpr bool PERM = false, AFTER_DRAIN = false;
+    static constexpr bool PERM = true, AFTER_DRAIN = false;
     bf16_t* Q; const float* gn_nope; PG8_LAS float* P;
     __device__ __forceinline__ void operator()(const f32x4 (&acc)[2][2][4][2], const Unit& u, int wr_, int wc_, int fr_, int fq_) const {
         int tx = threadIdx.x; asm volatile("" : "+v"(tx));
@@ -255,16 +256,16 @@
                     for (int bj = 0; bj < 2; ++bj) { const f32x4 pp = *(const PG8_LAS f32x4*)(P + (rl * 2 + bj) * 4);
                         const float rr = 1.0f / sqrtf(((pp[0] + pp[1]) + (pp[2] + pp[3])) * (1.0f / 128.0f) + RMS_EPS_F);
                         const int head = 2 * u.pn + bj;
-                        const unsigned qoff = (unsigned)(((b * 4 + head) * 8192 + s0 + rl) * 192 + wc * 32 + 4 * fq);
-#pragma unroll
-                        for (int n = 0; n < 2; ++n) { const f32x4 g = *(const f32x4*)(gn_nope + wc * 32 + n * 16 + 4 * fq);
-                            const f32x4 v = acc[ai][bj][m][n] * rr * g; u32x2 w; w.x = cvt_pk_bf16(v[0], v[1]); w.y = cvt_pk_bf16(v[2], v[3]);
-                            *(u32x2*)(Q + qoff + n * 16) = w; } }
+                        const unsigned qoff = (unsigned)(((b * 4 + head) * 8192 + s0 + rl) * 192 + wc * 32 + 8 * fq); u32x4 w;
+#pragma unroll
+                        for (int n = 0; n < 2; ++n) { const f32x4 g = *(const f32x4*)(gn_nope + wc * 32 + 8 * fq + 4 * n);
+                            const f32x4 v = acc[ai][bj][m][n] * rr * g; w[2 * n] = cvt_pk_bf16(v[0], v[1]); w[2 * n + 1] = cvt_pk_bf16(v[2], v[3]); }
+                        *(u32x4*)(Q + qoff) = w; }
                     asm volatile("" ::: "memory"); }
     }
 };
 struct EpiQR {
-    static constexpr bool PERM = false, AFTER_DRAIN = false;
+    static constexpr bool PERM = true, AFTER_DRAIN = false;
     bf16_t* Q; const float* gn_rope; const float* cosT; const float* sinT;
     __device__ __forceinline__ void operator()(const f32x4 (&acc)[2][2][4][2], const Unit& u, int wr_, int wc_, int fr_, int fq_) const {
         int tx = threadIdx.x; asm volatile("" : "+v"(tx));
@@ -282,19 +283,20 @@
                     const float rr = 1.0f / sqrtf(s * (1.0f / 64.0f) + RMS_EPS_F);
                     const size_t t = (size_t)u.pm * BM + rl;
                     bf16_t* qrow = Q + ((size_t)(b * 4 + wc) * 8192 + s0 + rl) * 192 + 128;
-#pragma unroll
-                    for (int n = 0; n < 2; ++n) { const int j0 = n * 16 + 4 * fq;
+                    u32x4 wa, wb;
+#pragma unroll
+                    for (int n = 0; n < 2; ++n) { const int j0 = 8 * fq + 4 * n;
                         const f32x4 c4 = *(const f32x4*)(cosT + t * 32 + j0), s4 = *(const f32x4*)(sinT + t * 32 + j0);
                         const f32x4 g1 = *(const f32x4*)(gn_rope + j0), g2 = *(const f32x4*)(gn_rope + 32 + j0);
                         const f32x4 y1 = acc[ai][0][m][n] * rr * g1, y2 = acc[ai][1][m][n] * rr * g2;
                         const f32x4 o1 = y1 * c4 - y2 * s4, o2 = y2 * c4 + y1 * s4;
-                        u32x2 w1, w2; w1.x = cvt_pk_bf16(o1[0], o1[1]); w1.y = cvt_pk_bf16(o1[2], o1[3]); w2.x = cvt_pk_bf16(o2[0], o2[1]); w2.y = cvt_pk_bf16(o2[2], o2[3]);
-                        *(u32x2*)(qrow + j0) = w1; *(u32x2*)(qrow + 32 + j0) = w2; }
+                        wa[2 * n] = cvt_pk_bf16(o1[0], o1[1]); wa[2 * n + 1] = cvt_pk_bf16(o1[2], o1[3]); wb[2 * n] = cvt_pk_bf16(o2[0], o2[1]); wb[2 * n + 1] = cvt_pk_bf16(o2[2], o2[3]); }
+                    *(u32x4*)(qrow + 8 * fq) = wa; *(u32x4*)(qrow + 32 + 8 * fq) = wb;
                     asm volatile("" ::: "memory"); }
     }
 };
 struct EpiKV {
-    static constexpr bool PERM = false, AFTER_DRAIN = false;
+    static constexpr bool PERM = true, AFTER_DRAIN = false;
     bf16_t* Kb; bf16_t* Vb; const float* gn_k; PG8_LAS float* P;
     __device__ __forceinline__ void operator()(const f32x4 (&acc)[2][2][4][2], const Unit& u, int wr_, int wc_, int fr_, int fq_) const {
         int tx = threadIdx.x; asm volatile("" : "+v"(tx));
@@ -317,11 +319,12 @@
                 const float rr = 1.0f / sqrtf(((pp[0] + pp[1]) + (pp[2] + pp[3])) * (1.0f / 128.0f) + RMS_EPS_F);
                 const size_t tok = (size_t)(b * 4 + u.pn) * 8192 + s0 + rl;
                 bf16_t* krow = Kb + tok * 192; bf16_t* vrow = Vb + tok * 128;
-#pragma unroll
-                for (int n = 0; n < 2; ++n) { const int d0 = wc * 32 + n * 16 + 4 * fq; const f32x4 g = *(const f32x4*)(gn_k + d0);
+                u32x4 w1, w2;
+#pragma unroll
+                for (int n = 0; n < 2; ++n) { const f32x4 g = *(const f32x4*)(gn_k + wc * 32 + 8 * fq + 4 * n);
                     const f32x4 kx = acc[ai][0][m][n] * rr * g, vx = acc[ai][1][m][n];
-                    u32x2 w1, w2; w1.x = cvt_pk_bf16(kx[0], kx[1]); w1.y = cvt_pk_bf16(kx[2], kx[3]); w2.x = cvt_pk_bf16(vx[0], vx[1]); w2.y = cvt_pk_bf16(vx[2], vx[3]);
-                    *(u32x2*)(krow + d0) = w1; *(u32x2*)(vrow + d0) = w2; }
+                    w1[2 * n] = cvt_pk_bf16(kx[0], kx[1]); w1[2 * n + 1] = cvt_pk_bf16(kx[2], kx[3]); w2[2 * n] = cvt_pk_bf16(vx[0], vx[1]); w2[2 * n + 1] = cvt_pk_bf16(vx[2], vx[3]); }
+                *(u32x4*)(krow + wc * 32 + 8 * fq) = w1; *(u32x4*)(vrow + wc * 32 + 8 * fq) = w2;
                 asm volatile("" ::: "memory"); }
     }
 };
@@ -339,7 +342,8 @@
 constexpr int NW = 8, QBLK = 32, KVBLK = 64, QB = NW * QBLK;
 constexpr int SHM_V = KVBLK * DV * 2, SHM_K = KVBLK * DQ * 2;
 constexpr int KPITCH = DQ * 2;
-constexpr int LDS_NEED = 2 * SHM_V + 2 * SHM_K + NW * 64 * 4;
+constexpr int NSLOT = 3;
+constexpr int LDS_WS = NSLOT * (SHM_V + SHM_K), LDS_QP = LDS_WS + NW * 64 * 4, LDS_NEED = LDS_QP + NW * 4096;
 #define KSWZ(row, colB) ((row) * 384 + ((colB) ^ (((row) & 7) << 4)))
 #define SBAR() __builtin_amdgcn_sched_barrier(0)
 __device__ __forceinline__ int v_st(int k, int c) { const int kk = (k & ~0xC) | ((k & 4) << 1) | ((k & 8) >> 1); return ((kk >> 3) * 4 + (c >> 5)) * 512 + ((kk & 7) * 32 + (c & 31)) * 2; }
@@ -381,23 +385,24 @@
     PK4(p0, 0, pa0); PK4(p0, 8, pa1); PK4(p1, 0, pa2); PK4(p1, 8, pa3);
 #undef PK4
 }
-template <int KB>
-__device__ __forceinline__ void qkt(f32x16& p0, f32x16& p1, const char* K_lds, int r32, int hi, const bf16x8* qr) {
+__device__ __forceinline__ void glds16(const void* gsrc, unsigned lds_dst) { unsigned keep;
+    asm volatile("s_mov_b32 %0, m0\n\ts_mov_b32 m0, %2\n\ts_nop 0\n\tglobal_load_lds_dwordx4 %1, off\n\ts_mov_b32 m0, %0" : "=&s"(keep) : "v"(gsrc), "s"(lds_dst) : "memory"); }
+__device__ __forceinline__ void qkt(f32x16& p0, f32x16& p1, const char* Kslot, int r32, int hi, const bf16x8* qr, const char* qsp) {
     p0 = f32x16{}; p1 = f32x16{};
     const char* kb[4];
 #pragma unroll
-    for (int dd = 0; dd < 4; ++dd) kb[dd] = K_lds + KB * SHM_K + KSWZ(r32, (dd * 16 + hi * 8) * 2);
+    for (int dd = 0; dd < 4; ++dd) kb[dd] = Kslot + KSWZ(r32, (dd * 16 + hi * 8) * 2);
 #pragma unroll
     for (int d0 = 0; d0 < 12; ++d0) { const char* a = kb[d0 & 3] + (d0 >> 2) * 128;
         bf16x8 b0 = *reinterpret_cast<const bf16x8*>(a);
         bf16x8 b1 = *reinterpret_cast<const bf16x8*>(a + 32 * KPITCH);
-        p0 = __builtin_amdgcn_mfma_f32_32x32x16_bf16(b0, qr[d0], p0, 0, 0, 0);
-        p1 = __builtin_amdgcn_mfma_f32_32x32x16_bf16(b1, qr[d0], p1, 0, 0, 0); }
-}
-template <int VB>
-__device__ __forceinline__ void pv_tile(f32x16* o, int vb0, bf16x8 pa0, bf16x8 pa1, bf16x8 pa2, bf16x8 pa3) {
-#define TRRD(dst, off) asm volatile("ds_read_b64_tr_b16 %0, %1 offset:%2" : "=&v"(dst) : "v"(vb0), "i"(off) : "memory")
-#define PV_D0(d0) do { s16x4 l0, l1, l2, l3, h0, h1, h2, h3; constexpr int b_ = VB * SHM_V + v_rd_off(d0, 0, 0);     \
+        const bf16x8 qf = d0 < 8 ? qr[d0] : *reinterpret_cast<const bf16x8*>(qsp + (d0 - 8) * 1024);
+        p0 = __builtin_amdgcn_mfma_f32_32x32x16_bf16(b0, qf, p0, 0, 0, 0);
+        p1 = __builtin_amdgcn_mfma_f32_32x32x16_bf16(b1, qf, p1, 0, 0, 0); }
+}
+__device__ __forceinline__ void pv_tile(f32x16* o, int vb, bf16x8 pa0, bf16x8 pa1, bf16x8 pa2, bf16x8 pa3) {
+#define TRRD(dst, off) asm volatile("ds_read_b64_tr_b16 %0, %1 offset:%2" : "=&v"(dst) : "v"(vb), "i"(off) : "memory")
+#define PV_D0(d0) do { s16x4 l0, l1, l2, l3, h0, h1, h2, h3; constexpr int b_ = v_rd_off(d0, 0, 0);     \
         TRRD(l0, b_); TRRD(h0, b_ + 2048); TRRD(l1, b_ + 4096); TRRD(h1, b_ + 6144); TRRD(l2, b_ + 8192); TRRD(h2, b_ + 10240); TRRD(l3, b_ + 12288); TRRD(h3, b_ + 14336); \
         asm volatile("s_waitcnt lgkmcnt(0)" ::: "memory"); SBAR();   \
         o[d0] = __builtin_amdgcn_mfma_f32_32x32x16_bf16(pa0, (bf16x8){l0[0], l0[1], l0[2], l0[3], h0[0], h0[1], h0[2], h0[3]}, o[d0], 0, 0, 0);   \
@@ -409,46 +414,54 @@
 #undef TRRD
 }
 struct BlockRef { const bf16* Q; const bf16* K; const bf16* V; bf16* O; int P0; };
-struct Stage { bf16x8 st_v0, st_v1, st_k0, st_k1, st_k2; };
-#define VMW() asm volatile("s_waitcnt vmcnt(0)" ::: "memory")
-#define SLOAD_H(Kp, Vp, k0) do { const bf16* vt_ = (Vp) + (size_t)(k0) * DV; const bf16* kt_ = (Kp) + (size_t)(k0) * DQ;     \
-                         S.st_v0 = load8(vt_ + voff); S.st_v1 = load8(vt_ + voff + 32 * DV);              \
-                         S.st_k0 = load8(kt_ + koff); S.st_k1 = load8(kt_ + koff + 64); S.st_k2 = load8(kt_ + koff + 128); } while (0)
-#define SWRITE_HK(bf) do { *(bf16x8*)(K_lds + (bf) * SHM_K + kws) = S.st_k0; *(bf16x8*)(K_lds + (bf) * SHM_K + kws + 128) = S.st_k1; *(bf16x8*)(K_lds + (bf) * SHM_K + kws + 256) = S.st_k2; } while (0)
-#define SWRITE_HV(bf) do { *(bf16x8*)(V_lds + (bf) * SHM_V + vst0) = S.st_v0; *(bf16x8*)(V_lds + (bf) * SHM_V + vst1) = S.st_v1; } while (0)
-#define SWRITE_H(bf) do { SWRITE_HV(bf); SWRITE_HK(bf); } while (0)
+#define WAIT_BAR(N) asm volatile("s_waitcnt vmcnt(" #N ") lgkmcnt(0)\n\ts_barrier" ::: "memory")
 __device__ __forceinline__ void attn_block(const BlockRef& cur, char* lds) {
     const int tid = opaque_tid(), wid = __builtin_amdgcn_readfirstlane(tid >> 6), lane = tid & 63, r32 = lane & 31, hi = lane >> 5;
     const int NT = cur.P0 / KVBLK + QB / KVBLK;
     const int qlo = cur.P0 + wid * QBLK, qm = qlo + r32 - 4 * hi;
-    char* V_lds = lds; char* K_lds = lds + 2 * SHM_V;
-    float* ws = (float*)(lds + 2 * SHM_V + 2 * SHM_K) + wid * 64; float* li_l = ws, * al_l = ws + 32;
+    char* V_lds = lds; char* K_lds = lds + NSLOT * SHM_V;
+    float* ws = (float*)(lds + LDS_WS) + wid * 64; float* li_l = ws, * al_l = ws + 32;
     float m_reg = -1e30f, l_reg = 0; f32x16 o[4] = {};
-    const int sr = tid >> 4, sc = (tid & 15) * 8, vst0 = v_st(sr, sc), vst1 = v_st(32 + sr, sc);
-    const int kr = tid >> 3, kc = tid & 7, kws = KSWZ(kr, kc * 16);
-    const unsigned voff = (unsigned)(sr * DV + sc), koff = (unsigned)(kr * DQ + kc * 8);
-    const int vb0 = (int)(uintptr_t)V_lds + v_rd_base(lane);
-    const bf16* Kh = cur.K; const bf16* Vh = cur.V;
-    Stage S; bf16x8 qr[12];
-#pragma unroll
-    for (int d0 = 0; d0 < 12; ++d0) qr[d0] = load8(cur.Q + (size_t)(wid * QBLK + r32) * DQ + d0 * 16 + hi * 8);
-    SLOAD_H(Kh, Vh, 0); VMW(); SWRITE_H(0);
-    __syncthreads();
+    const unsigned lds0 = (unsigned)(uintptr_t)lds;
+    const int vb0 = (int)lds0 + v_rd_base(lane);
+    unsigned kgo[3], vgo[2];
+#pragma unroll
+    for (int i = 0; i < 3; ++i) { const int ob = (wid * 3 + i) * 1024 + lane * 16, row = ob / 384, rem = ob % 384, g = rem >> 7, cp = (rem & 127) >> 4, c = cp ^ (row & 7);
+        kgo[i] = (unsigned)(row * 384 + g * 128 + c * 16); }
+#pragma unroll
+    for (int i = 0; i < 2; ++i) { const int ob = (wid * 2 + i) * 1024 + lane * 16, st = ob >> 9, rem = ob & 511, kk = (st >> 2) * 8 + (rem >> 6), c = (st & 3) * 32 + ((rem & 63) >> 1);
+        const int k = (kk & ~0xC) | ((kk & 4) << 1) | ((kk & 8) >> 1);
+        vgo[i] = (unsigned)(k * 256 + c * 2); }
+    const char* Kg = (const char*)cur.K; const char* Vg = (const char*)cur.V;
+#define DMA_TILE(t, slot) do { const char* kt_ = Kg + (size_t)(t) * (KVBLK * DQ * 2); const char* vt_ = Vg + (size_t)(t) * (KVBLK * DV * 2);                       \
+        const unsigned kd_ = lds0 + NSLOT * SHM_V + (slot) * SHM_K + wid * 3072, vd_ = lds0 + (slot) * SHM_V + wid * 2048;                                         \
+        glds16(kt_ + kgo[0], (unsigned)__builtin_amdgcn_readfirstlane(kd_)); glds16(kt_ + kgo[1], (unsigned)__builtin_amdgcn_readfirstlane(kd_ + 1024));           \
+        glds16(kt_ + kgo[2], (unsigned)__builtin_amdgcn_readfirstlane(kd_ + 2048));                                                                                \
+        glds16(vt_ + vgo[0], (unsigned)__builtin_amdgcn_readfirstlane(vd_)); glds16(vt_ + vgo[1], (unsigned)__builtin_amdgcn_readfirstlane(vd_ + 1024)); } while (0)
+    DMA_TILE(0, 0); DMA_TILE(1, 1);
+    bf16x8 qr[8];
+    char* qsp = lds + LDS_QP + wid * 4096 + lane * 16;
+#pragma unroll
+    for (int d0 = 0; d0 < 8; ++d0) qr[d0] = load8(cur.Q + (size_t)(wid * QBLK + r32) * DQ + d0 * 16 + hi * 8);
+#pragma unroll
+    for (int d0 = 8; d0 < 12; ++d0) *(bf16x8*)(qsp + (d0 - 8) * 1024) = load8(cur.Q + (size_t)(wid * QBLK + r32) * DQ + d0 * 16 + hi * 8);
+    WAIT_BAR(0);
 #define RESC(a) do { if (__any((a) < 1.f)) { if (hi == 0) al_l[r32] = (a); asm volatile("s_waitcnt lgkmcnt(0)" ::: "memory");              \
                      for (int d_ = 0; d_ < 4; ++d_) for (int r = 0; r < 16; ++r) o[d_][r] *= al_l[crow(r, hi)]; } } while (0)
 #define KBASE(t) ((t) * KVBLK)
 #define MASKT(P0_, P1_, t) do { const int kb_ = KBASE(t); if (kb_ + KVBLK - 1 > qlo) mask_tile(P0_, P1_, qm - kb_); } while (0)
     f32x16 p0, p1; float mn, al; bf16x8 pa0, pa1, pa2, pa3;
-#define STEP(t, BUF) do {                                                                                                     \
-        qkt<BUF>(p0, p1, K_lds, r32, hi, qr); SBAR();                                                                         \
-        if ((t) + 1 < NT) { SLOAD_H(Kh, Vh, KBASE((t) + 1)); SBAR(); }                                                        \
-        MASKT(p0, p1, (t)); partialSM(p0, p1, m_reg, mn, al);                                                                 \
-        RESC(al);                                                                                                             \
-        finishSM(p0, p1, al, l_reg, pa0, pa1, pa2, pa3); SBAR();                                                              \
-        pv_tile<BUF>(o, vb0, pa0, pa1, pa2, pa3); SBAR();                                                                     \
-        if ((t) + 1 < NT) { VMW(); SWRITE_H(1 - BUF); }                                                                       \
-        __syncthreads(); } while (0)
-    for (int t = 0; t < NT; t += 2) { STEP(t, 0); STEP(t + 1, 1); }
+    int sl = 0, sl2 = 2;
+    for (int t = 0; t < NT; ++t) {
+        if (t + 2 < NT) DMA_TILE(t + 2, sl2);
+        qkt(p0, p1, K_lds + sl * SHM_K, r32, hi, qr, qsp); SBAR();
+        MASKT(p0, p1, t); partialSM(p0, p1, m_reg, mn, al);
+        RESC(al);
+        finishSM(p0, p1, al, l_reg, pa0, pa1, pa2, pa3); SBAR();
+        pv_tile(o, vb0 + sl * SHM_V, pa0, pa1, pa2, pa3); SBAR();
+        if (t + 2 < NT) WAIT_BAR(5); else WAIT_BAR(0);
+        sl2 = sl; sl = (sl == NSLOT - 1) ? 0 : sl + 1;
+    }
     if (hi == 0) li_l[r32] = l_reg; asm volatile("s_waitcnt lgkmcnt(0)" ::: "memory");
     float rli[16];
 #pragma unroll
@@ -460,17 +473,13 @@
         for (int d0 = 0; d0 < 4; ++d0) { const float v = o[d0][r] * rli[r];
             const float vn = __shfl_xor(v, 1);
             if ((r32 & 1) == 0) *(unsigned*)(Ow + (size_t)orow * LDO + d0 * 32 + r32) = cvtpk(v, vn); } }
-    __syncthreads();
+    WAIT_BAR(0);
 #undef RESC
 #undef KBASE
 #undef MASKT
-#undef STEP
-}
-#undef VMW
-#undef SLOAD_H
-#undef SWRITE_HK
-#undef SWRITE_HV
-#undef SWRITE_H
+#undef DMA_TILE
+}
+#undef WAIT_BAR
 struct Item { int bh, qb0, qb1; };
 __device__ __forceinline__ Item decode(int L) { Item it; const int xcd = L & 7, k = L >> 3; it.bh = (k >> 4) * 8 + xcd; const int x = k & 15; it.qb0 = x; it.qb1 = 31 - x; return it; }
 __device__ __forceinline__ BlockRef mkref(const Item& it, int pass, const bf16* Q, const bf16* K, const bf16* V, bf16* mixed) {
@@ -480,7 +489,7 @@
     return r;
 }
 __device__ __forceinline__ void attn_phase(char* lds, const bf16* Q, const bf16* K, const bf16* V, bf16* mixed) {
-    for (int L = blockIdx.x; L < 256; L += gridDim.x) {
+    for (int L = blockIdx.x; L < 256; L += GRID) {
         const Item it = decode(L);
         attn_block(mkref(it, 0, Q, K, V, mixed), lds);
         attn_block(mkref(it, 1, Q, K, V, mixed), lds);
@@ -506,8 +515,8 @@
                  WS_GST = 143 * MiB, WS_GDV = 207 * MiB, WS_R = 208 * MiB, WS_BT = 464 * MiB, WS_RSS = 496 * MiB, WS_BIAS = 497 * MiB, WS_END = 498 * MiB;
 constexpr size_t WS_BAR = WS_MOD + 512 * 1024;
 constexpr size_t R_PROJ = 0, R_Q = 128 * MiB, R_K = 176 * MiB, R_V = 224 * MiB;
-constexpr int LDS_BYTES = 139264 + 64;
-constexpr int MISC_OFF = 139264;
+constexpr int MISC_OFF = 157696;
+constexpr int LDS_BYTES = MISC_OFF + 64;
 constexpr int EPI_OFF = 131072;
 
 __device__ __forceinline__ float bf2f(unsigned short v) { return __uint_as_float((unsigned)v << 16); }
@@ -533,8 +542,11 @@
 __device__ __forceinline__ void transpose_item(const float* W, int K, int N, int NP, bf16_t* WT, int map, LAS float* scr, int item, int lane) {
     const int nblk = NP / 32, kb = item / nblk, nb = item % nblk, k0 = 64 * kb, n0 = 32 * nb;
     const int sc = src_col(map, n0 + (lane & 31));
-#pragma unroll 8
-    for (int i = 0; i < 32; ++i) { const int kk = 2 * i + (lane >> 5); scr[kk * 33 + (lane & 31)] = sc >= 0 ? W[(size_t)(k0 + kk) * N + sc] : 0.f; }
+    float tv[32];
+#pragma unroll
+    for (int i = 0; i < 32; ++i) { const int kk = 2 * i + (lane >> 5); tv[i] = sc >= 0 ? W[(size_t)(k0 + kk) * N + sc] : 0.f; }
+#pragma unroll
+    for (int i = 0; i < 32; ++i) { const int kk = 2 * i + (lane >> 5); scr[kk * 33 + (lane & 31)] = tv[i]; }
     asm volatile("s_waitcnt lgkmcnt(0)" ::: "memory");
     const int c = lane & 7;
 #pragma unroll
@@ -551,7 +563,7 @@
     __syncthreads();
     const float* wp = w_ada + (size_t)l * DM * NMOD + n0 + lane;
     float a0 = 0.f, a1 = 0.f, a2 = 0.f, a3 = 0.f;
-#pragma unroll 8
+#pragma unroll 32
     for (int k = wave * 128; k < wave * 128 + 128; ++k) { const float w = wp[(size_t)k * NMOD]; a0 += sc[k] * w; a1 += sc[1024 + k] * w; a2 += sc[2048 + k] * w; a3 += sc[3072 + k] * w; }
     red[(wave * 4 + 0) * 64 + lane] = a0; red[(wave * 4 + 1) * 64 + lane] = a1; red[(wave * 4 + 2) * 64 + lane] = a2; red[(wave * 4 + 3) * 64 + lane] = a3;
     __syncthreads();
@@ -562,7 +574,7 @@
     __syncthreads();
 }
 __device__ __forceinline__ void prenorm_rows(const float* xin, bf16_t* an, float* rss, const float* modl, int coff) {
-    const int tid = opaque_tid(), lane = tid & 63, gw = blockIdx.x * 8 + (tid >> 6), NGW = gridDim.x * 8;
+    const int tid = opaque_tid(), lane = tid & 63, gw = blockIdx.x * 8 + (tid >> 6), NGW = GRID * 8;
     for (int t = gw; t < T; t += NGW) {
         const f32x4* xr = (const f32x4*)(xin + (size_t)t * DM) + lane; f32x4 v[4]; float ss = 0.f;
 #pragma unroll
@@ -577,7 +589,7 @@
     }
 }
 __device__ __forceinline__ void bias_rows(const bf16_t* Wt, int N, const float* modl, int soff, float* bias) {
-    const int tid = opaque_tid(), lane = tid & 63, gw = blockIdx.x * 8 + (tid >> 6), NGW = gridDim.x * 8;
+    const int tid = opaque_tid(), lane = tid & 63, gw = blockIdx.x * 8 + (tid >> 6), NGW = GRID * 8;
     for (int n = gw; n < N; n += NGW) {
         const u32x4 w0 = *(const u32x4*)(Wt + (size_t)n * 1024 + 16 * lane), w1 = *(const u32x4*)(Wt + (size_t)n * 1024 + 16 * lane + 8);
         float wf[16];
@@ -591,9 +603,10 @@
             s = wave_sum(s); if (lane == 0) bias[(size_t)b * N + n] = s; }
     }
 }
-__device__ __forceinline__ void prep_tokens(const bf16_t* proj, bf16_t* qn, bf16_t* kvn, bf16_t* Kb, const float* qa, const float* kva, const float* kr,
-                                            const float* cosT, const float* sinT) {
-    const int tid = opaque_tid(), lane = tid & 63, gw = blockIdx.x * 8 + (tid >> 6), NGW = gridDim.x * 8;
+__device__ __forceinline__ void prep_tokens(const bf16_t* __restrict__ proj, bf16_t* __restrict__ qn, bf16_t* __restrict__ kvn, bf16_t* __restrict__ Kb, const float* __restrict__ qa, const float* __restrict__ kva, const float* __restrict__ kr,
+                                            const float* __restrict__ cosT, const float* __restrict__ sinT) {
+    const int tid = opaque_tid(), lane = tid & 63, gw = blockIdx.x * 8 + (tid >> 6), NGW = GRID * 8;
+#pragma unroll 4
     for (int t = gw; t < T; t += NGW) {
         const bf16_t* pr = proj + (size_t)t * NIN;
         { const u32x2 w = *(const u32x2*)(pr + 1536 + 4 * lane);
@@ -618,7 +631,7 @@
     }
 }
 __device__ __forceinline__ void gla_pass_a(LAS float* ldsf, const bf16_t* proj, const float* wgu, const float* bg, float* Btab, float* Gst, float* Gdv) {
-    const int tid = opaque_tid(), lane = tid & 63, r = lane & 31, hh = lane >> 5, wv = tid >> 6, gw = blockIdx.x * 8 + wv, NGW = gridDim.x * 8;
+    const int tid = opaque_tid(), lane = tid & 63, r = lane & 31, hh = lane >> 5, wv = tid >> 6, gw = blockIdx.x * 8 + wv, NGW = GRID * 8;
     LAS float* Bw = ldsf + wv * 4096;
     for (int u = gw; u < 16 * 128 * 2; u += NGW) { const int item = u >> 1, dkb = u & 1;
         const int bh = item >> 7, n = item & 127, b = bh >> 2, h = bh & 3; const size_t row0 = (size_t)b * SEQ + (size_t)n * 64;
@@ -666,7 +679,7 @@
     }
 }
 __device__ __forceinline__ void gla_scan(float* Gst, const float* Gdv) {
-    const int gt = blockIdx.x * 512 + opaque_tid(), GT = gridDim.x * 512;
+    const int gt = blockIdx.x * 512 + opaque_tid(), GT = GRID * 512;
     for (int e = gt; e < 16 * 8192; e += GT) { const int bh = e >> 13, idx = e & 8191, dk = idx & 63;
         float* base = Gst + (size_t)bh * 128 * 8192 + idx; const float* dvp = Gdv + (size_t)bh * 128 * 64 + dk;
         float s = 0.f;
@@ -678,7 +691,7 @@
     }
 }
 __device__ __forceinline__ void gla_pass_c(const bf16_t* proj, const float* Btab, const float* Gst, const float* gout, bf16_t* mixed) {
-    const int tid = opaque_tid(), lane = tid & 63, r = lane & 31, hh = lane >> 5, gw = blockIdx.x * 8 + (tid >> 6), NGW = gridDim.x * 8;
+    const int tid = opaque_tid(), lane = tid & 63, r = lane & 31, hh = lane >> 5, gw = blockIdx.x * 8 + (tid >> 6), NGW = GRID * 8;
     for (int u = gw; u < 16 * 128 * 2; u += NGW) { const int item = u >> 1, tb = __builtin_amdgcn_readfirstlane(u & 1);
         const int bh = item >> 7, n = item & 127, b = bh >> 2, h = bh & 3; const size_t row0 = (size_t)b * SEQ + (size_t)n * 64;
         const int tl = 32 * tb + r;
@@ -775,11 +788,11 @@
     asm volatile("s_waitcnt vmcnt(0)" ::: "memory");
     __syncthreads();
     if (threadIdx.x == 0) {
-        unsigned* bar = b.bar;
+        unsigned* bar = b.bar; unsigned bx = b.x; asm volatile("" : "+s"(bx));
         __builtin_amdgcn_s_waitcnt(0);
         unsigned nloc = b.st[0], nx = b.st[1];
-        if (nloc == 0u) { xcd_barrier_complete(bar, b.x, nloc, nx); b.st[0] = nloc; b.st[1] = nx; }
-        const unsigned old = xb_add(&bar[XB_XSUB(b.x)], 1u);
+        if (nloc == 0u) { xcd_barrier_complete(bar, bx, nloc, nx); b.st[0] = nloc; b.st[1] = nx; }
+        const unsigned old = xb_add(&bar[XB_XSUB(bx)], 1u);
         const unsigned gen = old / nloc;
         if (old + 1u == (gen + 1u) * nloc) {
             __builtin_amdgcn_fence(__ATOMIC_RELEASE, "agent");
@@ -789,10 +802,10 @@
             if (og + 1u == (tg + 1u) * nx) xb_add(&bar[XB_TOPGEN], 1u);
             else XB_SPIN(xb_ld(&bar[XB_TOPGEN]) == tg, bar);
             __builtin_amdgcn_fence(__ATOMIC_ACQUIRE, "agent");
-            xb_add(&bar[XB_XGEN(b.x)], 1u);
+            xb_add(&bar[XB_XGEN(bx)], 1u);
             asm volatile("s_waitcnt vmcnt(0)" ::: "memory");
         } else {
-            XB_SPIN(xb_ld(&bar[XB_XGEN(b.x)]) == gen, bar);
+            XB_SPIN(xb_ld(&bar[XB_XGEN(bx)]) == gen, bar);
             __builtin_amdgcn_fence(__ATOMIC_ACQUIRE, "agent");
             asm volatile("s_waitcnt vmcnt(0)" ::: "memory");
         }
@@ -824,7 +837,7 @@
     extern __shared__ __attribute__((aligned(16))) unsigned char lds[];
     cg::grid_group grid = cg::this_grid();
     const int tid = opaque_tid(), lane = tid & 63, wave = __builtin_amdgcn_readfirstlane(tid >> 6);
-    const int G = gridDim.x;
+    constexpr int G = GRID;
     PG8_LAS unsigned char* ldsl = (PG8_LAS unsigned char*)lds;
     LAS float* ldsf = (LAS float*)lds;
     unsigned char* ws = a.ws;
@@ -950,7 +963,8 @@
         (void)hipFuncSetAttribute((const void*)mega_fwd, hipFuncAttributeMaxDynamicSharedMemorySize, mk::LDS_BYTES);
         if (hipOccupancyMaxActiveBlocksPerMultiprocessor(&per, (const void*)mega_fwd, 512, mk::LDS_BYTES) != hipSuccess || per < 1) per = 1;
         (void)hipGetLastError();
-        grid = cus * per; if (grid > 256) grid = 256;
+        if (cus * per < GRID) fprintf(stderr, "kernel_launch: device holds %d co-resident workgroups, kernel built for %d\n", cus * per, GRID);
+        grid = GRID;
     }
     if (grid < 0) return;
     (void)hipMemsetAsync((unsigned char*)d_ws + mk::WS_BAR, 0, XCD_BAR_WORDS * sizeof(unsigned), stream);
```
